# Kernel optimization log

Hardware: AMD Instinct MI355X
Metric: run time of the kernel (lower is better)

## Reference

```python
"""Hybrid autoregressive decoder trunk: DEPTH consecutive layers over the full sequence.

Each layer (all mixers causal, sandwich RMSNorm around every sub-layer):
  x += 0.5 * post(SwiGLU_1(pre(x)))            macaron half-step FFN
  x += post(Mixer_l(pre(x)))                   token mixing
  x += 0.5 * post(SwiGLU_2(pre(x)))            macaron half-step FFN
Even layers: Mixer = [RG-LRU head group | GLA head group] (one combined in-projection,
             concatenated outputs, one out-projection).
Odd layers:  Mixer = [mLSTM head group | multi-scale causal pooling group] (same wiring).

Input  x: (BATCH, SEQ, D_MODEL) float32.  Output: (BATCH, SEQ, D_MODEL).
"""
import jax, jax.numpy as jnp
from jax import lax

D_MODEL = 2048
BATCH = 4
SEQ = 8192
DEPTH = 4

D_MIX = D_MODEL
D_HALF = D_MIX // 2
D_FF = 5632
CONV_W = 4
LRU_HEADS = 8
LRU_HDIM = D_HALF // LRU_HEADS
LRU_C = 8.0
GLA_HEADS = 4
GLA_DK = D_HALF // 2 // GLA_HEADS
GLA_DV = D_HALF // GLA_HEADS
GLA_RANK = 16
GLA_TAU = 16.0
GLA_CHUNK = 64
MLSTM_HEADS = 4
MLSTM_HDIM = D_HALF // MLSTM_HEADS
MLSTM_BLOCK = 4
MLSTM_CHUNK = 64
POOL_WINDOWS = (2, 4, 8, 16)
POOL_GROUPS = 4
POOL_GDIM = D_HALF // POOL_GROUPS
EPS = 1e-6

EVEN_SPLITS = (D_HALF, D_HALF, GLA_HEADS * GLA_DK, GLA_HEADS * GLA_DK,
               GLA_HEADS * GLA_DV, GLA_HEADS * GLA_DV, GLA_RANK)
EVEN_IN = sum(EVEN_SPLITS)
ODD_SPLITS = (D_HALF, D_HALF, D_HALF)
ODD_IN = sum(ODD_SPLITS)
N_EVEN = (DEPTH + 1) // 2
N_ODD = DEPTH // 2


def split_cols(p, sizes):
    idx, acc = [], 0
    for s in sizes[:-1]:
        acc += s
        idx.append(acc)
    return jnp.split(p, idx, axis=-1)


def rmsnorm(x, g):
    xf = x.astype(jnp.float32)
    y = xf * lax.rsqrt(jnp.mean(xf * xf, axis=-1, keepdims=True) + EPS)
    return (y * g.astype(jnp.float32)).astype(x.dtype)


def head_rmsnorm(h, w):
    B, S, H, d = h.shape
    hf = h.astype(jnp.float32)
    hf = hf * lax.rsqrt(jnp.mean(hf * hf, axis=-1, keepdims=True) + EPS)
    return (hf.reshape(B, S, H * d) * w.astype(jnp.float32)).astype(h.dtype)


def swiglu(x, wg, wu, wd):
    return (jax.nn.silu(x @ wg) * (x @ wu)) @ wd


def causal_dwconv(x, w, b):
    C = x.shape[-1]
    y = lax.conv_general_dilated(x, w[:, None, :], window_strides=(1,),
                                 padding=[(w.shape[0] - 1, 0)],
                                 dimension_numbers=('NWC', 'WIO', 'NWC'),
                                 feature_group_count=C)
    return y + b


def blockdiag(x, w):
    B, S, _ = x.shape
    nb, bs, _ = w.shape
    return jnp.einsum('bsgi,gij->bsgj', x.reshape(B, S, nb, bs), w).reshape(B, S, nb * bs)


def rg_lru(xc, wa, ba, wx, bx, lam):
    r = jax.nn.sigmoid((blockdiag(xc, wa) + ba).astype(jnp.float32))
    i = jax.nn.sigmoid((blockdiag(xc, wx) + bx).astype(jnp.float32))
    log_a = -LRU_C * r * jax.nn.softplus(-lam.astype(jnp.float32))
    a = jnp.exp(log_a)
    b_in = jnp.sqrt(-jnp.expm1(2.0 * log_a)) * (i * xc.astype(jnp.float32))

    def combine(left, right):
        a1, b1 = left
        a2, b2 = right
        return a1 * a2, a2 * b1 + b2

    _, h = lax.associative_scan(combine, (a, b_in), axis=1)
    return h


def gla_chunked(q, k, v, log_alpha):
    B, S, H, dk = q.shape
    dv = v.shape[-1]
    L = GLA_CHUNK
    N = S // L

    def to_chunks(t):
        return t.astype(jnp.float32).reshape(B, N, L, H, t.shape[-1]).transpose(1, 0, 3, 2, 4)

    qc = to_chunks(q) * (dk ** -0.5)
    kc, vc, gc = to_chunks(k), to_chunks(v), to_chunks(log_alpha)
    causal = jnp.tril(jnp.ones((L, L), dtype=bool))

    def step(state, inp):
        qi, ki, vi, gi = inp
        bcum = jnp.cumsum(gi, axis=2)
        q_dec = qi * jnp.exp(bcum)
        k_inv = ki * jnp.exp(-bcum)
        scores = jnp.where(causal, jnp.einsum('bhtd,bhsd->bhts', q_dec, k_inv), 0.0)
        o = (jnp.einsum('bhts,bhsv->bhtv', scores, vi)
             + jnp.einsum('bhtd,bhdv->bhtv', q_dec, state))
        b_last = bcum[:, :, -1:, :]
        k_dec = ki * jnp.exp(b_last - bcum)
        new_state = (jnp.exp(b_last[:, :, 0, :])[..., None] * state
                     + jnp.einsum('bhsd,bhsv->bhdv', k_dec, vi))
        return new_state, o

    s0 = jnp.zeros((B, H, dk, dv), jnp.float32)
    _, o = lax.scan(step, s0, (qc, kc, vc, gc))
    return o.transpose(1, 0, 3, 2, 4).reshape(B, S, H, dv)


def mlstm_chunked(q, k, v, i_pre, f_pre):
    B, S, H, dh = q.shape
    L = MLSTM_CHUNK
    N = S // L

    def to_chunks(t):
        return t.astype(jnp.float32).reshape(B, N, L, H, dh).transpose(1, 0, 3, 2, 4)

    def gate_chunks(t):
        return t.astype(jnp.float32).reshape(B, N, L, H).transpose(1, 0, 3, 2)

    qc, vc = to_chunks(q), to_chunks(v)
    kc = to_chunks(k) * (dh ** -0.5)
    ic = gate_chunks(i_pre)
    lfc = jax.nn.log_sigmoid(gate_chunks(f_pre))
    causal = jnp.tril(jnp.ones((L, L), dtype=bool))

    def step(carry, inp):
        C, n, m = carry
        qi, ki, vi, ii, lfi = inp
        bcum = jnp.cumsum(lfi, axis=-1)
        D = bcum[..., :, None] - bcum[..., None, :] + ii[..., None, :]
        D = jnp.where(causal, D, -jnp.inf)
        inter = bcum + m[..., None]
        m_t = jnp.maximum(inter, jnp.max(D, axis=-1))
        W = jnp.exp(D - m_t[..., None])
        inter_w = jnp.exp(inter - m_t)
        qk = jnp.einsum('bhtd,bhsd->bhts', qi, ki) * W
        num = (jnp.einsum('bhts,bhsv->bhtv', qk, vi)
               + inter_w[..., None] * jnp.einsum('bhtd,bhvd->bhtv', qi, C))
        den = jnp.sum(qk, axis=-1) + inter_w * jnp.einsum('bhtd,bhd->bht', qi, n)
        h = num / jnp.maximum(jnp.abs(den), jnp.exp(-m_t))[..., None]
        b_L = bcum[..., -1]
        g = b_L[..., None] - bcum + ii
        m_new = jnp.maximum(b_L + m, jnp.max(g, axis=-1))
        decay = jnp.exp(b_L + m - m_new)
        w_s = jnp.exp(g - m_new[..., None])
        C_new = decay[..., None, None] * C + jnp.einsum('bhs,bhsv,bhsd->bhvd', w_s, vi, ki)
        n_new = decay[..., None] * n + jnp.einsum('bhs,bhsd->bhd', w_s, ki)
        return (C_new, n_new, m_new), h

    init = (jnp.zeros((B, H, dh, dh), jnp.float32),
            jnp.zeros((B, H, dh), jnp.float32),
            jnp.zeros((B, H), jnp.float32))
    _, h = lax.scan(step, init, (qc, kc, vc, ic, lfc))
    return h.transpose(1, 0, 3, 2, 4).reshape(B, S, H, dh)


def multiscale_pool(u, w, scale):
    B, S, _ = u.shape
    ug = u.astype(jnp.float32).reshape(B, S, POOL_GROUPS, POOL_GDIM)
    c0 = jnp.concatenate([jnp.zeros((B, 1, POOL_GROUPS, POOL_GDIM), jnp.float32),
                          jnp.cumsum(ug, axis=1)], axis=1)
    pos = jnp.arange(S)
    outs = []
    for gi, win in enumerate(POOL_WINDOWS):
        cg = c0[:, :, gi]
        lag = jnp.pad(cg, ((0, 0), (win - 1, 0), (0, 0)))[:, :S]
        cnt = jnp.minimum(pos + 1, win).astype(jnp.float32)[None, :, None]
        outs.append((cg[:, 1:] - lag) / cnt - ug[:, :, gi])
    p = jnp.stack(outs, axis=2)
    y = jnp.einsum('bsgi,gij->bsgj', p, w.astype(jnp.float32)).reshape(B, S, D_HALF)
    return (y * scale.astype(jnp.float32)).astype(u.dtype)


def even_mixer(u, w_in, w_out, conv_w, conv_b, wa, ba, wx, bx, lam, g_up, g_b, gla_norm):
    B, S, _ = u.shape
    xb, yb, q, k, v, r, glr = split_cols(u @ w_in, EVEN_SPLITS)
    xc = causal_dwconv(xb, conv_w, conv_b)
    a_out = (rg_lru(xc, wa, ba, wx, bx, lam) * jax.nn.gelu(yb.astype(jnp.float32))).astype(u.dtype)
    log_alpha = jax.nn.log_sigmoid((glr @ g_up + g_b).astype(jnp.float32)) / GLA_TAU
    o = gla_chunked(q.reshape(B, S, GLA_HEADS, GLA_DK), k.reshape(B, S, GLA_HEADS, GLA_DK),
                    v.reshape(B, S, GLA_HEADS, GLA_DV), log_alpha.reshape(B, S, GLA_HEADS, GLA_DK))
    b_out = head_rmsnorm(o.astype(u.dtype), gla_norm) * jax.nn.silu(r)
    return jnp.concatenate([a_out, b_out], axis=-1) @ w_out


def odd_mixer(u, w_in, w_out, conv_w, conv_b, wq, wk, wv, w_if, b_if, skip, mnorm, pool_w, pool_scale):
    B, S, _ = u.shape
    xm, z, pu = split_cols(u @ w_in, ODD_SPLITS)
    xc = jax.nn.silu(causal_dwconv(xm, conv_w, conv_b))
    q = blockdiag(xc, wq)
    k = blockdiag(xc, wk)
    v = blockdiag(xm, wv)
    gates = jnp.concatenate([q, k, v], axis=-1) @ w_if + b_if
    shp = (B, S, MLSTM_HEADS, MLSTM_HDIM)
    h = mlstm_chunked(q.reshape(shp), k.reshape(shp), v.reshape(shp),
                      gates[..., :MLSTM_HEADS], gates[..., MLSTM_HEADS:])
    c_out = jax.nn.sigmoid(z) * (head_rmsnorm(h.astype(u.dtype), mnorm) + skip * xc)
    d_out = multiscale_pool(pu, pool_w, pool_scale)
    return jnp.concatenate([c_out, d_out], axis=-1) @ w_out


def setup_inputs(seed: int = 0) -> dict:
    key = jax.random.key(seed)
    ks = jax.random.split(key, 30)
    f32 = jnp.float32

    def nrm(k, shape, scale):
        return jax.random.normal(k, shape, f32) * scale

    a0 = jax.random.uniform(ks[13], (N_EVEN, D_HALF), f32, 0.9, 0.999)
    p = a0 ** (1.0 / LRU_C)
    lru_lambda = jnp.log(p) - jnp.log1p(-p)
    f_bias = jnp.broadcast_to(jnp.linspace(3.0, 6.0, MLSTM_HEADS, dtype=f32), (N_ODD, MLSTM_HEADS))
    b_if = jnp.concatenate([nrm(ks[25], (N_ODD, MLSTM_HEADS), 0.1),
                            f_bias + nrm(ks[26], (N_ODD, MLSTM_HEADS), 0.1)], axis=-1)
    nb = D_HALF // MLSTM_BLOCK
    return {
        'x': nrm(ks[0], (BATCH, SEQ, D_MODEL), 1.0),
        'norm_g': 1.0 + nrm(ks[1], (DEPTH, 6, D_MODEL), 0.02),
        'ffn_wg': nrm(ks[2], (DEPTH, 2, D_MODEL, D_FF), D_MODEL ** -0.5),
        'ffn_wu': nrm(ks[3], (DEPTH, 2, D_MODEL, D_FF), D_MODEL ** -0.5),
        'ffn_wd': nrm(ks[4], (DEPTH, 2, D_FF, D_MODEL), D_FF ** -0.5),
        'ev_w_in': nrm(ks[5], (N_EVEN, D_MODEL, EVEN_IN), D_MODEL ** -0.5),
        'ev_w_out': nrm(ks[6], (N_EVEN, D_MIX, D_MODEL), D_MIX ** -0.5),
        'lru_conv_w': nrm(ks[7], (N_EVEN, CONV_W, D_HALF), CONV_W ** -0.5),
        'lru_conv_b': nrm(ks[8], (N_EVEN, D_HALF), 0.02),
        'lru_wa': nrm(ks[9], (N_EVEN, LRU_HEADS, LRU_HDIM, LRU_HDIM), LRU_HDIM ** -0.5),
        'lru_ba': nrm(ks[10], (N_EVEN, D_HALF), 0.02),
        'lru_wx': nrm(ks[11], (N_EVEN, LRU_HEADS, LRU_HDIM, LRU_HDIM), LRU_HDIM ** -0.5),
        'lru_bx': nrm(ks[12], (N_EVEN, D_HALF), 0.02),
        'lru_lambda': lru_lambda,
        'gla_w_gate': nrm(ks[14], (N_EVEN, GLA_RANK, GLA_HEADS * GLA_DK), GLA_RANK ** -0.5),
        'gla_b_gate': nrm(ks[15], (N_EVEN, GLA_HEADS * GLA_DK), 0.02),
        'gla_norm': 1.0 + nrm(ks[16], (N_EVEN, GLA_HEADS * GLA_DV), 0.02),
        'od_w_in': nrm(ks[17], (N_ODD, D_MODEL, ODD_IN), D_MODEL ** -0.5),
        'od_w_out': nrm(ks[18], (N_ODD, D_MIX, D_MODEL), D_MIX ** -0.5),
        'mlstm_conv_w': nrm(ks[19], (N_ODD, CONV_W, D_HALF), CONV_W ** -0.5),
        'mlstm_conv_b': nrm(ks[20], (N_ODD, D_HALF), 0.02),
        'mlstm_wq': nrm(ks[21], (N_ODD, nb, MLSTM_BLOCK, MLSTM_BLOCK), MLSTM_BLOCK ** -0.5),
        'mlstm_wk': nrm(ks[22], (N_ODD, nb, MLSTM_BLOCK, MLSTM_BLOCK), MLSTM_BLOCK ** -0.5),
        'mlstm_wv': nrm(ks[23], (N_ODD, nb, MLSTM_BLOCK, MLSTM_BLOCK), MLSTM_BLOCK ** -0.5),
        'mlstm_w_if': nrm(ks[24], (N_ODD, 3 * D_HALF, 2 * MLSTM_HEADS), (3 * D_HALF) ** -0.5),
        'mlstm_b_if': b_if,
        'mlstm_skip': 1.0 + nrm(ks[27], (N_ODD, D_HALF), 0.02),
        'mlstm_norm': 1.0 + nrm(ks[28], (N_ODD, D_HALF), 0.02),
        'pool_w': nrm(ks[29], (N_ODD, POOL_GROUPS, POOL_GDIM, POOL_GDIM), POOL_GDIM ** -0.5),
        'pool_scale': 1.0 + nrm(jax.random.fold_in(ks[29], 1), (N_ODD, D_HALF), 0.02),
    }


def reference(x, norm_g, ffn_wg, ffn_wu, ffn_wd, ev_w_in, ev_w_out, lru_conv_w, lru_conv_b,
              lru_wa, lru_ba, lru_wx, lru_bx, lru_lambda, gla_w_gate, gla_b_gate, gla_norm,
              od_w_in, od_w_out, mlstm_conv_w, mlstm_conv_b, mlstm_wq, mlstm_wk, mlstm_wv,
              mlstm_w_if, mlstm_b_if, mlstm_skip, mlstm_norm, pool_w, pool_scale):
    for layer in range(DEPTH):
        g = norm_g[layer]
        j = layer // 2
        h = swiglu(rmsnorm(x, g[0]), ffn_wg[layer, 0], ffn_wu[layer, 0], ffn_wd[layer, 0])
        x = x + 0.5 * rmsnorm(h, g[1])
        u = rmsnorm(x, g[2])
        if layer % 2 == 0:
            m = even_mixer(u, ev_w_in[j], ev_w_out[j], lru_conv_w[j], lru_conv_b[j],
                           lru_wa[j], lru_ba[j], lru_wx[j], lru_bx[j], lru_lambda[j],
                           gla_w_gate[j], gla_b_gate[j], gla_norm[j])
        else:
            m = odd_mixer(u, od_w_in[j], od_w_out[j], mlstm_conv_w[j], mlstm_conv_b[j],
                          mlstm_wq[j], mlstm_wk[j], mlstm_wv[j], mlstm_w_if[j], mlstm_b_if[j],
                          mlstm_skip[j], mlstm_norm[j], pool_w[j], pool_scale[j])
        x = x + rmsnorm(m, g[3])
        h = swiglu(rmsnorm(x, g[4]), ffn_wg[layer, 1], ffn_wu[layer, 1], ffn_wd[layer, 1])
        x = x + 0.5 * rmsnorm(h, g[5])
    return x
```

## Files before the change

kernel.hip:

```cpp
#include <hip/hip_runtime.h>
#include <cstdio>
#include <cstdint>
__device__ __forceinline__ int otid() { int t = (int)threadIdx.x; asm volatile("" : "+v"(t)); return t; }
__device__ __forceinline__ int obid() { int b = (int)blockIdx.x; asm volatile("" : "+s"(b)); return b; }
namespace pg8 {
#define PG8_LAS __attribute__((address_space(3)))
typedef unsigned short bf16_t;
typedef short bf16x8 __attribute__((ext_vector_type(8)));
typedef float f32x4 __attribute__((ext_vector_type(4)));
typedef unsigned u32x4 __attribute__((ext_vector_type(4)));
constexpr int BM = 256, BK = 64, HALF = 128, HTB = HALF * BK * 2  , STAGE_BYTES = 8 * HTB, NXCD = 8, WGM = 4;

__host__ __device__ __forceinline__ int lds_byte(int r, int c) { const int st = (r >> 4) * 2 + (c >> 5), rr = r & 15, cc = c & 31, ob = rr * 64 + cc * 2; return st * 1024 + (ob ^ (((ob >> 9) & 1) << 5)); }
__host__ __device__ __forceinline__ void stage_rc(int b, int& R, int& C) { const int st = b / 1024, sb = b % 1024, swz = sb ^ (((sb >> 9) & 1) << 5); R = (st >> 1) * 16 + swz / 64; C = (st & 1) * 32 + (swz % 64) / 2; }
__host__ __device__ __forceinline__ int perm32(int rho) { const int n = rho >> 4, i = rho & 15; return 8 * (i >> 2) + 4 * n + (i & 3); }

struct Unit { int pm, pn; };
struct Gemm { const bf16_t* A; const bf16_t* Bt; int M, N, K; };

struct StaticOrder {
    int nM, nN, nwg, G, c, wgm;
    __host__ __device__ void init(int M, int N, int G_, int c_, int wgm_ = WGM) { nM = M / BM; nN = N / BM; nwg = nM * nN; G = G_; c = c_; wgm = wgm_; }
    __host__ __device__ bool next(int i, Unit& u) const {
        const long L = (long)i * G + c; if (L >= nwg) return false;
        int wgid = (int)L; { const int q = nwg / NXCD, r = nwg % NXCD, xcd = wgid % NXCD, off = wgid / NXCD; wgid = (xcd < r ? xcd * (q + 1) : r * (q + 1) + (xcd - r) * q) + off; }
        const int nig = wgm * nN, gid = wgid / nig, fm = gid * wgm, gsz = (nM - fm) < wgm ? (nM - fm) : wgm;
        u.pm = fm + ((wgid % nig) % gsz); u.pn = (wgid % nig) / gsz; return true;
    }
    __device__ __forceinline__ void a_ready(const Unit&) const {}
    __device__ __forceinline__ void done(const Unit&) const {}
};

__device__ __forceinline__ unsigned cvt_pk_bf16(float lo, float hi) { unsigned r; asm volatile("v_cvt_pk_bf16_f32 %0, %1, %2" : "=v"(r) : "v"(lo), "v"(hi)); return r; }
typedef float f32x2 __attribute__((ext_vector_type(2)));
__device__ __forceinline__ float silu_f(float x) { return x * __builtin_amdgcn_rcpf(1.0f + __expf(-x)); }
struct EpiSwiglu {
    static constexpr bool PERM = true, AFTER_DRAIN = false;
    bf16_t* O; int ldc; const float* rs;
    __device__ __forceinline__ void stage(const Unit& u, PG8_LAS unsigned char* area, int wr, int lane) const {
        const float* src = rs + u.pm * BM + wr * 64 + lane;
        __builtin_amdgcn_global_load_lds((const unsigned*)src, (PG8_LAS unsigned*)area, 4, 0, 0);
        __builtin_amdgcn_global_load_lds((const unsigned*)(src + HALF), (PG8_LAS unsigned*)(area + 256), 4, 0, 0);
    }
    __device__ __forceinline__ void operator()(const f32x4 (&acc)[2][2][4][2], const Unit& u, int wr, int wc, int fr, int fq, const PG8_LAS unsigned char* area) const {
        const int row0 = u.pm * BM + wr * 64 + fr, col0 = u.pn * HALF + wc * 32 + 8 * fq; (void)row0;
        bf16_t* const obase = O + (((size_t)u.pm * (ldc / BK) + 2 * u.pn + (wc >> 1)) * BM + wr * 64 + fr) * BK + (wc & 1) * 32 + 8 * fq;
        float rsv[2][4];
#pragma unroll
        for (int ai = 0; ai < 2; ++ai)
#pragma unroll
            for (int m = 0; m < 4; ++m) rsv[ai][m] = *(const PG8_LAS float*)(area + ai * 256 + (m * 16 + fr) * 4);
#pragma unroll
        for (int ai = 0; ai < 2; ++ai)
#pragma unroll
            for (int m = 0; m < 4; ++m) { bf16_t* rowp = obase + (ai * HALF + m * 16) * BK; const float r_ = rsv[ai][m], r2 = r_ * -1.4426950408889634f, rr = r_ * r_;
                const f32x4 t0 = acc[ai][0][m][0] * r2, t1 = acc[ai][0][m][1] * r2;
                f32x4 d0, d1, q0, q1;
#pragma unroll
                for (int i = 0; i < 4; ++i) { d0[i] = __builtin_amdgcn_exp2f(t0[i]); d1[i] = __builtin_amdgcn_exp2f(t1[i]); }
                d0 = d0 + 1.0f; d1 = d1 + 1.0f;
#pragma unroll
                for (int i = 0; i < 4; ++i) { q0[i] = __builtin_amdgcn_rcpf(d0[i]); q1[i] = __builtin_amdgcn_rcpf(d1[i]); }
                const f32x4 o0 = (acc[ai][0][m][0] * acc[ai][1][m][0]) * rr * q0, o1 = (acc[ai][0][m][1] * acc[ai][1][m][1]) * rr * q1;
                u32x4 w; w.x = cvt_pk_bf16(o0[0], o0[1]); w.y = cvt_pk_bf16(o0[2], o0[3]); w.z = cvt_pk_bf16(o1[0], o1[1]); w.w = cvt_pk_bf16(o1[2], o1[3]);
                *(u32x4*)rowp = w; }
    }
};
struct EpiBf16P {
    static constexpr bool PERM = true, AFTER_DRAIN = false;
    bf16_t* O; int ldc; const float* rs;
    __device__ __forceinline__ void stage(const Unit& u, PG8_LAS unsigned char* area, int wr, int lane) const {
        if (rs) { const float* src = rs + u.pm * BM + wr * 64 + lane;
            __builtin_amdgcn_global_load_lds((const unsigned*)src, (PG8_LAS unsigned*)area, 4, 0, 0);
            __builtin_amdgcn_global_load_lds((const unsigned*)(src + HALF), (PG8_LAS unsigned*)(area + 256), 4, 0, 0); }
    }
    __device__ __forceinline__ void operator()(const f32x4 (&acc)[2][2][4][2], const Unit& u, int wr, int wc, int fr, int fq, const PG8_LAS unsigned char* area) const {
        const int row0 = u.pm * BM + wr * 64 + fr, col0 = u.pn * BM + wc * 32 + 8 * fq;
        float rsv[2][4];
#pragma unroll
        for (int ai = 0; ai < 2; ++ai)
#pragma unroll
            for (int m = 0; m < 4; ++m) rsv[ai][m] = rs ? *(const PG8_LAS float*)(area + ai * 256 + (m * 16 + fr) * 4) : 1.0f;
#pragma unroll
        for (int ai = 0; ai < 2; ++ai)
#pragma unroll
            for (int m = 0; m < 4; ++m) { bf16_t* rowp = O + (size_t)(row0 + ai * HALF + m * 16) * ldc + col0; const float r_ = rsv[ai][m];
#pragma unroll
                for (int bj = 0; bj < 2; ++bj) { const f32x4 v0 = acc[ai][bj][m][0] * r_, v1 = acc[ai][bj][m][1] * r_;
                    u32x4 w; w.x = cvt_pk_bf16(v0[0], v0[1]); w.y = cvt_pk_bf16(v0[2], v0[3]); w.z = cvt_pk_bf16(v1[0], v1[1]); w.w = cvt_pk_bf16(v1[2], v1[3]);
                    *(u32x4*)(rowp + bj * HALF) = w; } }
    }
};

template <class Epi, class Sched, bool ALIGN_EPI = false, bool SP2 = false, bool ABLK = false, bool BBLK = false>
__device__ __forceinline__ void gemm_phase(PG8_LAS unsigned char* lds, const Gemm g, const Sched& S, const Epi& E) {
    const int tid = otid(), wid = __builtin_amdgcn_readfirstlane(tid >> 6), lane = tid & 63, wr = wid >> 2, wc = wid & 3, fr = lane & 15, fq = lane >> 4;
    const int K = g.K, nt = K / BK;
    unsigned voffA[2], voffB[2];
#pragma unroll
    for (int i = 0; i < 2; ++i) { int R, C; stage_rc(tid * 16 + i * 8192, R, C); const int Rb = Epi::PERM ? ((R & ~31) + perm32(R & 31)) : R;
        voffA[i] = ABLK ? (unsigned)(R * BK + C) * 2u : (unsigned)(R * K + C) * 2u; voffB[i] = BBLK ? (unsigned)(Rb * BK + C) * 2u : (unsigned)(Rb * K + C) * 2u; }
    const size_t kstepB = BBLK ? (size_t)BM * BK * 2 : (size_t)(BK * 2), kstepA = ABLK ? (size_t)BM * BK * 2 : (size_t)(BK * 2);
    const size_t hstepB = BBLK ? (size_t)HALF * BK * 2 : (size_t)HALF * K * 2, hstepA = ABLK ? (size_t)HALF * BK * 2 : (size_t)HALF * K * 2;
    const size_t tstep = (size_t)BM * K * 2;
    const unsigned ldsw = (unsigned)wid * 1024u;
    const int aoff = lds_byte(wr * 64 + fr, fq * 8), boff = lds_byte(wc * 32 + fr, fq * 8);
#define PG8_SA(b, h) (((b) * 2 + (h)) * HTB)
#define PG8_SB(b, h) ((4 + (b) * 2 + (h)) * HTB)
#define PG8_STAGE(bufoff, gbase, voff) do { _Pragma("unroll") for (int _i = 0; _i < 2; ++_i) \
        __builtin_amdgcn_global_load_lds((const unsigned*)((const char*)(gbase) + (voff)[_i]), (PG8_LAS unsigned*)(lds + (bufoff) + ldsw + _i * 8192), 16, 0, 0); } while (0)
#define PG8_LDA(dst, b, h) do { _Pragma("unroll") for (int m = 0; m < 4; ++m) _Pragma("unroll") for (int k = 0; k < 2; ++k) dst[m][k] = *(const PG8_LAS bf16x8*)(lds + PG8_SA(b, h) + aoff + m * 2048 + k * 1024); } while (0)
#define PG8_LDB(dst, b, h) do { _Pragma("unroll") for (int n = 0; n < 2; ++n) _Pragma("unroll") for (int k = 0; k < 2; ++k) dst[n][k] = *(const PG8_LAS bf16x8*)(lds + PG8_SB(b, h) + boff + n * 2048 + k * 1024); } while (0)
#define PG8_MMA(ai, bj, At, Bt) do { __builtin_amdgcn_s_setprio(1); _Pragma("unroll") for (int m = 0; m < 4; ++m) _Pragma("unroll") for (int n = 0; n < 2; ++n) _Pragma("unroll") for (int k = 0; k < 2; ++k) \
        acc[ai][bj][m][n] = __builtin_amdgcn_mfma_f32_16x16x32_bf16(Bt[n][k], At[m][k], acc[ai][bj][m][n], 0, 0, 0); __builtin_amdgcn_s_setprio(0); } while (0)
#define PG8_WAIT_V(n) asm volatile("s_waitcnt vmcnt(" #n ")" ::: "memory")
#define PG8_WAIT_L(n) asm volatile("s_waitcnt lgkmcnt(" #n ")" ::: "memory")
#define PG8_BAR __builtin_amdgcn_s_barrier()
#define PG8_SCHED __builtin_amdgcn_sched_barrier(0)
    Unit cur, nxt; int ui = 0;
    if (!S.next(0, cur)) return;
    f32x4 acc[2][2][4][2];
#pragma unroll
    for (int a = 0; a < 2; ++a)
#pragma unroll
        for (int b = 0; b < 2; ++b)
#pragma unroll
            for (int m = 0; m < 4; ++m)
#pragma unroll
                for (int n = 0; n < 2; ++n) acc[a][b][m][n] = (f32x4){0.f, 0.f, 0.f, 0.f};
    bf16x8 At[4][2], B0[2][2], B1[2][2];
    const char* cA = (const char*)g.A + (size_t)cur.pm * tstep; const char* cB = (const char*)g.Bt + (size_t)cur.pn * tstep;
    S.a_ready(cur);
    if constexpr (SP2) {
        PG8_STAGE(PG8_SB(0, 0), cB, voffB); PG8_STAGE(PG8_SB(0, 1), cB + hstepB, voffB); PG8_STAGE(PG8_SA(0, 0), cA, voffA); PG8_STAGE(PG8_SA(0, 1), cA + hstepA, voffA);
        if (wr == 1) PG8_BAR;
        PG8_WAIT_V(2); PG8_BAR;
        PG8_STAGE(PG8_SB(1, 0), cB + kstepB, voffB); PG8_STAGE(PG8_SA(1, 0), cA + kstepA, voffA); PG8_STAGE(PG8_SB(1, 1), cB + hstepB + kstepB, voffB);
        PG8_WAIT_V(6); PG8_BAR;
    } else {
        PG8_STAGE(PG8_SB(0, 0), cB, voffB); PG8_STAGE(PG8_SA(0, 0), cA, voffA); PG8_STAGE(PG8_SB(0, 1), cB + hstepB, voffB); PG8_STAGE(PG8_SA(0, 1), cA + hstepA, voffA);
        if (wr == 1) PG8_BAR;
        PG8_WAIT_V(4); PG8_BAR;
        PG8_STAGE(PG8_SB(1, 0), cB + kstepB, voffB); PG8_STAGE(PG8_SA(1, 0), cA + kstepA, voffA); PG8_STAGE(PG8_SB(1, 1), cB + hstepB + kstepB, voffB);
        PG8_WAIT_V(6); PG8_BAR;
    }
    for (;;) {
        const bool has_next = S.next(ui + 1, nxt);
        PG8_LAS unsigned char* const rs_area = lds + STAGE_BYTES + wid * 512;
        E.stage(cur, rs_area, wr, lane);
        const char* nA = has_next ? (const char*)g.A + (size_t)nxt.pm * tstep : cA; const char* nB = has_next ? (const char*)g.Bt + (size_t)nxt.pn * tstep : cB;
        for (int t = 0; t < nt; t += 2) {
            const bool last = (t == nt - 2);
            const char* a1 = cA + (size_t)(t + 1) * kstepA;
            const char* a2 = last ? nA : cA + (size_t)(t + 2) * kstepA; const char* b2 = last ? nB : cB + (size_t)(t + 2) * kstepB;
            const char* a3 = a2 + kstepA; const char* b3 = b2 + kstepB;
            if (last && has_next) S.a_ready(nxt);
            if constexpr (SP2) {
            PG8_LDB(B0, 0, 0); PG8_LDB(B1, 0, 1); PG8_SCHED; PG8_LDA(At, 0, 0); PG8_STAGE(PG8_SA(1, 1), a1 + hstepA, voffA);
            PG8_WAIT_V(8); PG8_WAIT_L(0); PG8_BAR; PG8_MMA(0, 0, At, B0); PG8_MMA(0, 1, At, B1); PG8_BAR; PG8_SCHED;
            PG8_LDA(At, 0, 1); PG8_STAGE(PG8_SB(0, 0), b2, voffB); PG8_STAGE(PG8_SB(0, 1), b2 + hstepB, voffB); PG8_STAGE(PG8_SA(0, 0), a2, voffA);
            PG8_WAIT_V(8); PG8_WAIT_L(0); PG8_BAR; PG8_MMA(1, 0, At, B0); PG8_MMA(1, 1, At, B1); PG8_BAR; PG8_SCHED;
            PG8_LDB(B0, 1, 0); PG8_LDB(B1, 1, 1); PG8_SCHED; PG8_LDA(At, 1, 0); PG8_STAGE(PG8_SA(0, 1), a2 + hstepA, voffA);
            PG8_WAIT_V(8); PG8_WAIT_L(0); PG8_BAR; PG8_MMA(0, 0, At, B0); PG8_MMA(0, 1, At, B1); PG8_BAR; PG8_SCHED;
            PG8_LDA(At, 1, 1); PG8_STAGE(PG8_SB(1, 0), b3, voffB); PG8_STAGE(PG8_SB(1, 1), b3 + hstepB, voffB); PG8_STAGE(PG8_SA(1, 0), a3, voffA);
            PG8_WAIT_V(8); PG8_WAIT_L(0); PG8_BAR; PG8_MMA(1, 0, At, B0); PG8_MMA(1, 1, At, B1); PG8_BAR; PG8_SCHED;
            } else {
            PG8_LDB(B0, 0, 0); PG8_SCHED; PG8_LDA(At, 0, 0); PG8_STAGE(PG8_SA(1, 1), a1 + hstepA, voffA);
            PG8_WAIT_L(8); PG8_BAR; PG8_WAIT_L(0); PG8_MMA(0, 0, At, B0); PG8_BAR; PG8_SCHED;
            PG8_LDB(B1, 0, 1); PG8_STAGE(PG8_SB(0, 0), b2, voffB);
            PG8_BAR; PG8_WAIT_L(0); PG8_MMA(0, 1, At, B1); PG8_BAR;
            PG8_LDA(At, 0, 1); PG8_STAGE(PG8_SA(0, 0), a2, voffA);
            PG8_BAR; PG8_WAIT_L(0); PG8_MMA(1, 0, At, B0); PG8_BAR; PG8_SCHED;
            PG8_STAGE(PG8_SB(0, 1), b2 + hstepB, voffB);
            PG8_WAIT_V(6); PG8_BAR; PG8_MMA(1, 1, At, B1); PG8_BAR;
            PG8_LDB(B0, 1, 0); PG8_SCHED; PG8_LDA(At, 1, 0); PG8_STAGE(PG8_SA(0, 1), a2 + hstepA, voffA);
            PG8_WAIT_L(8); PG8_BAR; PG8_WAIT_L(0); PG8_MMA(0, 0, At, B0); PG8_BAR; PG8_SCHED;
            PG8_LDB(B1, 1, 1); PG8_STAGE(PG8_SB(1, 0), b3, voffB);
            PG8_BAR; PG8_WAIT_L(0); PG8_MMA(0, 1, At, B1); PG8_BAR;
            PG8_LDA(At, 1, 1); PG8_STAGE(PG8_SA(1, 0), a3, voffA);
            PG8_BAR; PG8_WAIT_L(0); PG8_MMA(1, 0, At, B0); PG8_BAR; PG8_SCHED;
            PG8_STAGE(PG8_SB(1, 1), b3 + hstepB, voffB);
            PG8_WAIT_V(6); PG8_BAR; PG8_MMA(1, 1, At, B1); PG8_BAR;
            }
        }
        if constexpr (ALIGN_EPI) { if (wr == 0) PG8_BAR; }
        if constexpr (!Epi::AFTER_DRAIN) { E(acc, cur, wr, wc, fr, fq, rs_area); S.done(cur); }
        if (!has_next) break;
#pragma unroll
        for (int a = 0; a < 2; ++a)
#pragma unroll
            for (int b = 0; b < 2; ++b)
#pragma unroll
                for (int m = 0; m < 4; ++m)
#pragma unroll
                    for (int n = 0; n < 2; ++n) acc[a][b][m][n] = (f32x4){0.f, 0.f, 0.f, 0.f};
        cur = nxt; cA = nA; cB = nB; ++ui;
        if constexpr (ALIGN_EPI) { if (wr == 1) PG8_BAR; }
    }
    PG8_WAIT_V(0);
    if constexpr (!ALIGN_EPI) { if (wr == 0) PG8_BAR; }
    PG8_BAR;
    if constexpr (Epi::AFTER_DRAIN) { E.fused(acc, cur, wr, wc, fr, fq, lds, wid, lane); S.done(cur); }
#undef PG8_SA
#undef PG8_SB
#undef PG8_STAGE
#undef PG8_LDA
#undef PG8_LDB
#undef PG8_MMA
#undef PG8_WAIT_V
#undef PG8_WAIT_L
#undef PG8_BAR
#undef PG8_SCHED
}
}

#define LAS __attribute__((address_space(3)))
using pg8::bf16_t; using pg8::bf16x8; using pg8::f32x4; using pg8::u32x4;
typedef unsigned u32x2 __attribute__((ext_vector_type(2)));

constexpr int BATCH = 4, SEQ = 8192, DM = 2048, DFF = 5632, M = BATCH * SEQ, NCH = SEQ / 64, DEPTH = 4;
constexpr int EV_N = 5136, EV_NP = 5376, OD_N = 3072;
constexpr float EPS = 1e-6f;
constexpr int NTHREADS = 512, NWAVES = 8, LDS_BYTES = 147456;
#ifndef WGM_FFN1
#define WGM_FFN1 4
#endif
#ifndef WGM_FFN2
#define WGM_FFN2 4
#endif
#ifndef WGM_MIN
#define WGM_MIN 4
#endif
#ifndef WGM_MOUT
#define WGM_MOUT 4
#endif
#ifndef FFN_SPLIT
#define FFN_SPLIT 1
#endif

constexpr size_t MiB = (size_t)1 << 20;
constexpr size_t WS_CTL = 0;
constexpr size_t WS_W1A = 1 * MiB;
constexpr size_t WS_W1B = 45 * MiB;
constexpr size_t WS_W2A = 89 * MiB;
constexpr size_t WS_W2B = 111 * MiB;
constexpr size_t WS_WIN = 133 * MiB;
constexpr size_t WS_WOUT = 154 * MiB;
constexpr size_t WS_WAT = 162 * MiB;
constexpr size_t WS_WXT = WS_WAT + 262144;
constexpr size_t WS_POOLT = WS_WAT + 524288;
constexpr size_t WS_U = 163 * MiB;
constexpr size_t WS_HB = 291 * MiB;
constexpr size_t WS_HO = 643 * MiB;
constexpr size_t WS_MX = WS_HO;
constexpr size_t WS_S = 1290 * MiB;
constexpr size_t WS_XB = 1306 * MiB;
constexpr size_t WS_RS = 1434 * MiB;
constexpr size_t WS_END = 1435 * MiB;
constexpr size_t WS_UG = WS_MX, WS_SS = WS_MX + 256 * MiB, WS_BC = WS_MX + 384 * MiB, WS_HLOC = WS_MX + 448 * MiB, WS_APROD = WS_MX + 512 * MiB;
constexpr size_t WS_UM = WS_MX, WS_CS = WS_MX + 256 * MiB, WS_XC = WS_MX + 512 * MiB, WS_Q = WS_MX + 576 * MiB;
constexpr size_t WS_V = WS_HB + 192 * MiB, WS_KB = WS_HB + 256 * MiB;
constexpr size_t WS_CARA = WS_S, WS_CARH = WS_S + 2 * MiB, WS_DEC = WS_S + 4 * MiB, WS_GATES = WS_S + 5 * MiB, WS_SC = WS_S + 6 * MiB, WS_MS = WS_S + 7 * MiB, WS_NU = WS_S + 8 * MiB, WS_NS = WS_S + 10 * MiB;

enum { I_X = 0, I_NORMG, I_WG, I_WU, I_WD, I_EVIN, I_EVOUT, I_LCW, I_LCB, I_LWA, I_LBA, I_LWX, I_LBX, I_LLAM, I_GWG, I_GBG, I_GNORM,
       I_ODIN, I_ODOUT, I_MCW, I_MCB, I_MWQ, I_MWK, I_MWV, I_MWIF, I_MBIF, I_MSKIP, I_MNORM, I_POOLW, I_POOLS };

struct KP { const float* in[30]; float* out; unsigned char* ws; };
#define GP(T, off) ((T*)(p.ws + (off)))

__device__ __forceinline__ float bf2f(bf16_t b) { return __uint_as_float(((unsigned)b) << 16); }
__device__ __forceinline__ float bflo(unsigned w) { return __uint_as_float(w << 16); }
__device__ __forceinline__ float bfhi(unsigned w) { return __uint_as_float(w & 0xffff0000u); }
__device__ __forceinline__ bf16_t f2bf(float f) { unsigned u = __float_as_uint(f); u += 0x7fffu + ((u >> 16) & 1u); return (bf16_t)(u >> 16); }
__device__ __forceinline__ unsigned pk2(float lo, float hi) { return (unsigned)f2bf(lo) | ((unsigned)f2bf(hi) << 16); }
__device__ __forceinline__ float wave_sum(float v) {
#pragma unroll
    for (int o = 1; o < 64; o <<= 1) v += __shfl_xor(v, o);
    return v;
}
__device__ __forceinline__ float wave_max(float v) {
#pragma unroll
    for (int o = 1; o < 64; o <<= 1) v = fmaxf(v, __shfl_xor(v, o));
    return v;
}
__device__ __forceinline__ float sigmoid_f(float x) { return 1.0f / (1.0f + __expf(-x)); }
__device__ __forceinline__ float logsigmoid_f(float x) { return fminf(x, 0.0f) - __logf(1.0f + __expf(-fabsf(x))); }
__device__ __forceinline__ float one_minus_exp_f(float x) { const float ser = -x * (1.0f + x * (0.5f + x * (0.16666667f + x * (0.041666668f + x * 0.008333334f)))); return x > -0.25f ? ser : 1.0f - __expf(x); }
__device__ __forceinline__ float gelu_tanh_f(float x) { const float y = 0.7978845608028654f * (x + 0.044715f * x * x * x); const float t = 1.0f - 2.0f / (__expf(2.0f * y) + 1.0f); return 0.5f * x * (1.0f + t); }
#define MFMA16(a, b, c) __builtin_amdgcn_mfma_f32_16x16x32_bf16((a), (b), (c), 0, 0, 0)
__device__ __forceinline__ bf16x8 lds_frag(const LAS bf16_t* base, int ld, int r0, int k0, int lane) { return *(const LAS bf16x8*)(base + (r0 + (lane & 15)) * ld + k0 + (lane >> 4) * 8); }
__device__ __forceinline__ bf16x8 glb_frag(const bf16_t* base, int ld, int r0, int k0, int lane) { return *(const bf16x8*)(base + (size_t)(r0 + (lane & 15)) * ld + k0 + (lane >> 4) * 8); }
#define F4ZERO ((f32x4){0.f, 0.f, 0.f, 0.f})
typedef short s16x4 __attribute__((ext_vector_type(4)));
__device__ __forceinline__ bf16x8 tr_frag(const LAS bf16_t* base, int ld, int kA, int kB, int n0, int lane) {
    const int q = (lane >> 2) & 3, pp = lane & 3;
    const s16x4 lo = __builtin_amdgcn_ds_read_tr16_b64_v4i16((LAS s16x4*)(base + (kA + q) * ld + n0 + 4 * pp));
    const s16x4 hi = __builtin_amdgcn_ds_read_tr16_b64_v4i16((LAS s16x4*)(base + (kB + q) * ld + n0 + 4 * pp));
    return __builtin_shufflevector(lo, hi, 0, 1, 2, 3, 4, 5, 6, 7);
}
__device__ __forceinline__ bf16x8 lds_frag_perm(const LAS bf16_t* base, int ld, int r0, int k0, int lane) {
    const LAS bf16_t* pr = base + (r0 + (lane & 15)) * ld + k0 + 4 * (lane >> 4);
    const s16x4 lo = *(const LAS s16x4*)pr, hi = *(const LAS s16x4*)(pr + 16);
    return __builtin_shufflevector(lo, hi, 0, 1, 2, 3, 4, 5, 6, 7);
}

struct WItem { const float* W; bf16_t* WT; const float* gk; int K, N, k0, n0, drow0; bool big; };
__device__ __forceinline__ WItem w_item(const KP& p, int l, int it) {
    const int j = l >> 1; const bool even = (l & 1) == 0;
    constexpr int FI = (DM / 64) * (DFF / 64);
    const int n_in = even ? (DM / 64) * ((EV_N + 63) / 64) : (DM / 64) * (OD_N / 64), n_out = (DM / 64) * (DM / 64);
    WItem w; w.gk = nullptr; w.big = true; int mode = 0, r;
    if (it < 6 * FI) { const int mtx = it / FI; r = it % FI; const int s = mtx / 3, kind = mtx % 3; const size_t wo = (size_t)(l * 2 + s) * DM * DFF;
        if (kind == 0) { w.W = p.in[I_WG] + wo; w.K = DM; w.N = DFF; w.WT = GP(bf16_t, s ? WS_W1B : WS_W1A); mode = 1; w.gk = p.in[I_NORMG] + (size_t)(l * 6 + (s ? 4 : 0)) * DM; }
        else if (kind == 1) { w.W = p.in[I_WU] + wo; w.K = DM; w.N = DFF; w.WT = GP(bf16_t, s ? WS_W1B : WS_W1A); mode = 2; w.gk = p.in[I_NORMG] + (size_t)(l * 6 + (s ? 4 : 0)) * DM; }
        else { w.W = p.in[I_WD] + wo; w.K = DFF; w.N = DM; w.WT = GP(bf16_t, s ? WS_W2B : WS_W2A); } }
    else { r = it - 6 * FI;
        if (r < n_in) { w.K = DM; w.WT = GP(bf16_t, WS_WIN); w.gk = p.in[I_NORMG] + (size_t)(l * 6 + 2) * DM; if (even) { w.W = p.in[I_EVIN] + (size_t)j * DM * EV_N; w.N = EV_N; } else { w.W = p.in[I_ODIN] + (size_t)j * DM * OD_N; w.N = OD_N; } }
        else if (r < n_in + n_out) { r -= n_in; w.K = DM; w.N = DM; w.WT = GP(bf16_t, WS_WOUT); w.W = (even ? p.in[I_EVOUT] : p.in[I_ODOUT]) + (size_t)j * DM * DM; }
        else { r -= n_in + n_out; w.big = false;
            if (even) { const int mi = r >> 2; r &= 3; w.K = 128; w.N = 128; const int hd = mi & 7; w.W = (mi < 8 ? p.in[I_LWA] : p.in[I_LWX]) + (size_t)(j * 8 + hd) * 16384; w.WT = GP(bf16_t, mi < 8 ? WS_WAT : WS_WXT) + hd * 16384; }
            else { const int g = r >> 4; r &= 15; w.K = 256; w.N = 256; w.W = p.in[I_POOLW] + (size_t)(j * 4 + g) * 65536; w.WT = GP(bf16_t, WS_POOLT) + g * 65536; } } }
    const int nkb = w.K >> 6, nbi = r / nkb, kb = r % nkb;
    w.n0 = nbi * 64; w.k0 = kb * 64; w.drow0 = mode == 0 ? w.n0 : ((w.n0 >> 7) * 256 + (w.n0 & 127) + (mode == 2 ? 128 : 0));
    return w;
}
__device__ __forceinline__ void tr_load(const WItem& w, f32x4 (&v)[16], float& gl, int lane) {
    const int r4 = lane >> 4, c16 = lane & 15, nl = w.n0 + 4 * c16; const bool ok = nl < w.N;
    gl = w.gk ? w.gk[w.k0 + lane] : 1.0f;
    const float* src = w.W + (size_t)(w.k0 + r4) * w.N + nl; const size_t step = (size_t)4 * w.N;
#pragma unroll
    for (int i = 0; i < 16; ++i) { v[i] = ok ? __builtin_nontemporal_load((const f32x4*)src) : F4ZERO; src += step; asm volatile("" : "+v"(src)); }
}
__device__ __forceinline__ void tr_store(const WItem& w, const f32x4 (&v)[16], float gl, LAS float* scr, int lane) {
    const int r4 = lane >> 4, c16 = lane & 15;
#pragma unroll
    for (int i = 0; i < 16; ++i) { const float gg = __shfl(gl, 4 * i + r4); LAS float* d = scr + (4 * i + r4) * 65 + 4 * c16; d[0] = v[i][0] * gg; d[1] = v[i][1] * gg; d[2] = v[i][2] * gg; d[3] = v[i][3] * gg; }
    asm volatile("s_waitcnt lgkmcnt(0)" ::: "memory");
    const int c = lane & 7;
#pragma unroll
    for (int jj = 0; jj < 8; ++jj) { const int nn = (lane >> 3) + 8 * jj; const LAS float* s = scr + (8 * c) * 65 + nn;
        u32x4 o; o.x = pk2(s[0 * 65], s[1 * 65]); o.y = pk2(s[2 * 65], s[3 * 65]); o.z = pk2(s[4 * 65], s[5 * 65]); o.w = pk2(s[6 * 65], s[7 * 65]);
        if (w.n0 + nn < w.N) { const int dr = w.drow0 + nn; bf16_t* dst = w.big ? w.WT + ((((size_t)(dr >> 8) * (w.K >> 6) + (w.k0 >> 6)) * 256 + (dr & 255)) << 6) + 8 * c : w.WT + (size_t)dr * w.K + w.k0 + 8 * c; asm volatile("global_store_dwordx4 %0, %1, off sc1\n\ts_nop 1" :: "v"(dst), "v"(o) : "memory"); } }
    asm volatile("s_waitcnt lgkmcnt(0)" ::: "memory");
}
__device__ __forceinline__ void ph_weights(const KP& p, int l, LAS unsigned char* lds) {
    const int tid = otid(), lane = tid & 63, wave = tid >> 6;
    LAS float* scr = (LAS float*)(lds + wave * 16640);
    const int gw = obid() * NWAVES + wave, NGW = gridDim.x * NWAVES;
    const bool even = (l & 1) == 0;
    constexpr int FI = (DM / 64) * (DFF / 64);
    const int n_in = even ? (DM / 64) * ((EV_N + 63) / 64) : (DM / 64) * (OD_N / 64), n_out = (DM / 64) * (DM / 64);
    const int total = 6 * FI + n_in + n_out + 64;
    f32x4 v[16]; float gl = 1.0f;
    if (gw < total) { const WItem w0 = w_item(p, l, gw); tr_load(w0, v, gl, lane); }
    for (int it = gw; it < total; it += NGW) {
        const int itn = it + NGW; f32x4 vn[16]; float gln = 1.0f;
        if (itn < total) { const WItem wn = w_item(p, l, itn); tr_load(wn, vn, gln, lane); }
        { const WItem wc = w_item(p, l, it); tr_store(wc, v, gl, scr, lane); }
        gl = gln;
#pragma unroll
        for (int i = 0; i < 16; ++i) v[i] = vn[i];
    }
    if (even) {
        bf16_t* pz = GP(bf16_t, WS_WIN) + (size_t)(EV_N >> 8) * DM * 256; constexpr int per_kt = (256 - (EV_N & 255)) * 64 * 2 / 16;
        for (int i = obid() * NTHREADS + tid; i < (DM / 64) * per_kt; i += gridDim.x * NTHREADS) { const int kt = i / per_kt, o = i % per_kt; ((u32x4*)(pz + ((size_t)kt * 256 + (EV_N & 255)) * 64))[o] = (u32x4){0u, 0u, 0u, 0u}; }
    }
}

constexpr int Q_FI = (DM / 64) * (DFF / 64), Q_NOUT = (DM / 64) * (DM / 64), CW_QCTR = 8192;
__device__ __forceinline__ int q_nin(int l) { return (l & 1) ? (DM / 64) * (OD_N / 64) : (DM / 64) * ((EV_N + 63) / 64); }
__device__ __forceinline__ int q_total(int l, int part) { return part == 0 ? 3 * Q_FI + q_nin(l) + 64 : 3 * Q_FI + Q_NOUT; }
__device__ __forceinline__ int q_map(int l, int part, int q) {
    const int nin = q_nin(l);
    if (part == 0) return q < 3 * Q_FI ? q : (q < 3 * Q_FI + nin ? 6 * Q_FI + (q - 3 * Q_FI) : 6 * Q_FI + nin + Q_NOUT + (q - 3 * Q_FI - nin));
    return q < 3 * Q_FI ? 3 * Q_FI + q : 6 * Q_FI + nin + (q - 3 * Q_FI);
}
__device__ __forceinline__ bool fill_step(const KP& p, int l, int part, LAS unsigned char* lds) {
    if (l < 0 || l >= DEPTH) return false;
    const int tid = otid(), lane = tid & 63, wave = __builtin_amdgcn_readfirstlane(tid >> 6);
    LAS float* scr = (LAS float*)(lds + wave * 16640);
    const int total = q_total(l, part), home = (obid() + wave) & 7;
    unsigned* ctr0 = (unsigned*)(p.ws + WS_CTL) + CW_QCTR + (size_t)((l * 2 + part) * 8) * 64;
    for (int k = 0; k < 8; ++k) { const int sh = (home + k) & 7, cnt = (total - sh + 7) >> 3; unsigned* ctr = ctr0 + sh * 64;
        if ((int)__builtin_amdgcn_readfirstlane(__hip_atomic_load(ctr, __ATOMIC_RELAXED, __HIP_MEMORY_SCOPE_AGENT)) >= cnt) continue;
        unsigned jq = 0u; if (lane == 0) jq = __hip_atomic_fetch_add(ctr, 1u, __ATOMIC_RELAXED, __HIP_MEMORY_SCOPE_AGENT);
        jq = (unsigned)__builtin_amdgcn_readfirstlane((int)jq);
        if ((int)jq >= cnt) continue;
        const WItem w = w_item(p, l, q_map(l, part, (int)jq * 8 + sh)); f32x4 v[16]; float gl; tr_load(w, v, gl, lane); tr_store(w, v, gl, scr, lane);
        return true; }
    return false;
}
__device__ __forceinline__ void ph_weights_drain(const KP& p, int l, int part, LAS unsigned char* lds) {
    while (fill_step(p, l, part, lds)) {}
    if (part == 0 && (l & 1) == 0) {
        const int tid = otid(); bf16_t* pz = GP(bf16_t, WS_WIN) + (size_t)(EV_N >> 8) * DM * 256; constexpr int per_kt = (256 - (EV_N & 255)) * 64 * 2 / 16;
        for (int i = obid() * NTHREADS + tid; i < (DM / 64) * per_kt; i += gridDim.x * NTHREADS) { const int kt = i / per_kt, o = i % per_kt; ((u32x4*)(pz + ((size_t)kt * 256 + (EV_N & 255)) * 64))[o] = (u32x4){0u, 0u, 0u, 0u}; }
    }
}
__device__ __forceinline__ void ph_weights_part(const KP& p, int l, int part, LAS unsigned char* lds) {
    const int tid = otid(), lane = tid & 63, wave = tid >> 6;
    LAS float* scr = (LAS float*)(lds + wave * 16640);
    const int gw = obid() * NWAVES + wave, NGW = gridDim.x * NWAVES, total = q_total(l, part);
    for (int q = gw; q < total; q += NGW) { const WItem w = w_item(p, l, q_map(l, part, q)); f32x4 v[16]; float gl; tr_load(w, v, gl, lane); tr_store(w, v, gl, scr, lane); }
    if (part == 0 && (l & 1) == 0) {
        bf16_t* pz = GP(bf16_t, WS_WIN) + (size_t)(EV_N >> 8) * DM * 256; constexpr int per_kt = (256 - (EV_N & 255)) * 64 * 2 / 16;
        for (int i = obid() * NTHREADS + tid; i < (DM / 64) * per_kt; i += gridDim.x * NTHREADS) { const int kt = i / per_kt, o = i % per_kt; ((u32x4*)(pz + ((size_t)kt * 256 + (EV_N & 255)) * 64))[o] = (u32x4){0u, 0u, 0u, 0u}; }
    }
}

#define XB_OFF(r, lane) ((((size_t)((r) >> 8) * 32 + ((lane) >> 3)) * 256 + ((r) & 255)) * 64 + 8 * ((lane) & 7))
#define XB_JSTEP (8 * 256 * 64 / 8)
__device__ __forceinline__ size_t mix_off(int r, int c) { return ((((size_t)(r >> 8) * 32 + (c >> 6)) * 256 + (r & 255)) << 6) + (c & 63); }
__device__ __forceinline__ void ph_norm0(const float* xin, bf16_t* xb, float* rsq) {
    const int tid = otid(), lane = tid & 63, wave = tid >> 6;
    const int gw = obid() * NWAVES + wave, NGW = gridDim.x * NWAVES;
    f32x4 vn[8];
    if (gw < M) { const f32x4* xr = (const f32x4*)(xin + (size_t)gw * DM) + 2 * lane;
#pragma unroll
        for (int jx = 0; jx < 4; ++jx) { vn[2 * jx] = __builtin_nontemporal_load(xr + 128 * jx); vn[2 * jx + 1] = __builtin_nontemporal_load(xr + 128 * jx + 1); } }
    for (int row = gw; row < M; row += NGW) {
        f32x4 v[8]; float ss = 0.f;
#pragma unroll
        for (int jx = 0; jx < 8; ++jx) v[jx] = vn[jx];
        const int nrow = row + NGW;
        if (nrow < M) { const f32x4* xr = (const f32x4*)(xin + (size_t)nrow * DM) + 2 * lane;
#pragma unroll
            for (int jx = 0; jx < 4; ++jx) { vn[2 * jx] = __builtin_nontemporal_load(xr + 128 * jx); vn[2 * jx + 1] = __builtin_nontemporal_load(xr + 128 * jx + 1); } }
#pragma unroll
        for (int jx = 0; jx < 8; ++jx) ss += (v[jx][0] * v[jx][0] + v[jx][1] * v[jx][1]) + (v[jx][2] * v[jx][2] + v[jx][3] * v[jx][3]);
        ss = wave_sum(ss); if (lane == 0) rsq[row] = rsqrtf(ss * (1.0f / DM) + EPS);
        u32x4* xo = (u32x4*)(xb + XB_OFF(row, lane));
#pragma unroll
        for (int jx = 0; jx < 4; ++jx) { const f32x4 a = v[2 * jx], c = v[2 * jx + 1]; xo[XB_JSTEP * jx] = (u32x4){pk2(a[0], a[1]), pk2(a[2], a[3]), pk2(c[0], c[1]), pk2(c[2], c[3])}; }
    }
}
__device__ __forceinline__ void ph_norm(const bf16_t* xin, const bf16_t* h, float scale, const float* ga, bf16_t* xout16, float* xout32, float* rsq) {
    const int tid = otid(), lane = tid & 63, wave = tid >> 6;
    const int gw = obid() * NWAVES + wave, NGW = gridDim.x * NWAVES;
    u32x4 xn[4], hn[4];
    if (gw < M) { const u32x4* xr = (const u32x4*)(xin + XB_OFF(gw, lane)); const u32x4* hr = (const u32x4*)(h + (size_t)gw * DM) + lane;
#pragma unroll
        for (int jx = 0; jx < 4; ++jx) { xn[jx] = xr[XB_JSTEP * jx]; hn[jx] = __builtin_nontemporal_load(hr + 64 * jx); } }
    for (int row = gw; row < M; row += NGW) {
        u32x4 xw[4], hw[4];
#pragma unroll
        for (int jx = 0; jx < 4; ++jx) { xw[jx] = xn[jx]; hw[jx] = hn[jx]; }
        const int nrow = row + NGW;
        if (nrow < M) { const u32x4* xr = (const u32x4*)(xin + XB_OFF(nrow, lane)); const u32x4* hr = (const u32x4*)(h + (size_t)nrow * DM) + lane;
#pragma unroll
            for (int jx = 0; jx < 4; ++jx) { xn[jx] = xr[XB_JSTEP * jx]; hn[jx] = __builtin_nontemporal_load(hr + 64 * jx); } }
        float hv[32]; float ss = 0.f;
#pragma unroll
        for (int jx = 0; jx < 4; ++jx) { const unsigned w4[4] = {hw[jx].x, hw[jx].y, hw[jx].z, hw[jx].w};
#pragma unroll
            for (int e = 0; e < 4; ++e) { const float a = bflo(w4[e]), c = bfhi(w4[e]); hv[8 * jx + 2 * e] = a; hv[8 * jx + 2 * e + 1] = c; ss += a * a + c * c; } }
        ss = wave_sum(ss); const float rsh = rsqrtf(ss * (1.0f / DM) + EPS) * scale;
        float xv[32]; float s2 = 0.f;
#pragma unroll
        for (int jx = 0; jx < 4; ++jx) { const unsigned w4[4] = {xw[jx].x, xw[jx].y, xw[jx].z, xw[jx].w}; const f32x4 g0 = ((const f32x4*)ga)[128 * jx + 2 * lane], g1 = ((const f32x4*)ga)[128 * jx + 2 * lane + 1];
            const float g8[8] = {g0[0], g0[1], g0[2], g0[3], g1[0], g1[1], g1[2], g1[3]};
#pragma unroll
            for (int e = 0; e < 4; ++e) { const float a = bflo(w4[e]) + hv[8 * jx + 2 * e] * g8[2 * e] * rsh, c = bfhi(w4[e]) + hv[8 * jx + 2 * e + 1] * g8[2 * e + 1] * rsh; xv[8 * jx + 2 * e] = a; xv[8 * jx + 2 * e + 1] = c; s2 += a * a + c * c; } }
        s2 = wave_sum(s2); if (lane == 0) rsq[row] = rsqrtf(s2 * (1.0f / DM) + EPS);
        if (xout16) { u32x4* xo = (u32x4*)(xout16 + XB_OFF(row, lane));
#pragma unroll
            for (int jx = 0; jx < 4; ++jx) xo[XB_JSTEP * jx] = (u32x4){pk2(xv[8 * jx], xv[8 * jx + 1]), pk2(xv[8 * jx + 2], xv[8 * jx + 3]), pk2(xv[8 * jx + 4], xv[8 * jx + 5]), pk2(xv[8 * jx + 6], xv[8 * jx + 7])}; }
        if (xout32) { f32x4* xo = (f32x4*)(xout32 + (size_t)row * DM) + 2 * lane;
#pragma unroll
            for (int jx = 0; jx < 4; ++jx) { xo[128 * jx] = (f32x4){xv[8 * jx], xv[8 * jx + 1], xv[8 * jx + 2], xv[8 * jx + 3]}; xo[128 * jx + 1] = (f32x4){xv[8 * jx + 4], xv[8 * jx + 5], xv[8 * jx + 6], xv[8 * jx + 7]}; } }
    }
}

struct LruC { bf16x8 fa[4], fx[4]; float w0, w1, w2, w3, cb, ba, bx, sp; };
struct LruPre { u32x4 rv[3]; };
__device__ __forceinline__ void lru_local_consts(const KP& p, LruC& C, int j, int hd, int tid) {
    const int lane = tid & 63, wave = tid >> 6, c0 = hd * 128, ccq = c0 + (tid & 127), cj = c0 + wave * 16 + (lane & 15);
    const bf16_t* waT = GP(const bf16_t, WS_WAT) + (size_t)hd * 16384; const bf16_t* wxT = GP(const bf16_t, WS_WXT) + (size_t)hd * 16384;
#pragma unroll
    for (int ks = 0; ks < 4; ++ks) { C.fa[ks] = glb_frag(waT, 128, wave * 16, ks * 32, lane); C.fx[ks] = glb_frag(wxT, 128, wave * 16, ks * 32, lane); }
    const float* cw = p.in[I_LCW] + (size_t)j * 4096; C.w0 = cw[ccq]; C.w1 = cw[1024 + ccq]; C.w2 = cw[2048 + ccq]; C.w3 = cw[3072 + ccq]; C.cb = p.in[I_LCB][j * 1024 + ccq];
    C.ba = p.in[I_LBA][j * 1024 + cj]; C.bx = p.in[I_LBX][j * 1024 + cj]; C.sp = log1pf(__expf(-p.in[I_LLAM][j * 1024 + cj]));
#pragma unroll
    for (int ks = 0; ks < 4; ++ks) { asm volatile("" : "+v"(C.fa[ks])); asm volatile("" : "+v"(C.fx[ks])); }
    asm volatile("" : "+v"(C.w0), "+v"(C.w1), "+v"(C.w2), "+v"(C.w3), "+v"(C.cb), "+v"(C.ba), "+v"(C.bx), "+v"(C.sp));
}
__device__ __forceinline__ void lru_local_load(const KP& p, LruPre& P, int b, int n, int hd, int tid) {
    const bf16_t* Z = GP(const bf16_t, WS_HB); const int row0 = b * SEQ + n * 64, c0 = hd * 128;
#pragma unroll
    for (int k = 0; k < 3; ++k) { const int idx = tid + NTHREADS * k, rr = idx >> 4, sg = idx & 15; P.rv[k] = (u32x4){0u, 0u, 0u, 0u};
        if (idx < 67 * 16 && n * 64 + rr - 3 >= 0) P.rv[k] = *(const u32x4*)(Z + (size_t)(row0 + rr - 3) * EV_NP + c0 + sg * 8); }
}
__device__ __forceinline__ void lru_local_unit(const KP& p, const LruC& C, int b, int n, int hd, LAS unsigned char* lds, LruPre& pre, bool has_next, int b2, int n2, int hd2) {
    const int tid = otid(), lane = tid & 63, wave = __builtin_amdgcn_readfirstlane(tid >> 6);
    LAS bf16_t* A = (LAS bf16_t*)lds;
    LAS bf16_t* Rw = (LAS bf16_t*)(lds + 17408);
    LAS float* LA = (LAS float*)(lds + 35840); LAS float* BI = (LAS float*)(lds + 69632); LAS float* SEG = (LAS float*)(lds + 103424);
    const int row0 = b * SEQ + n * 64, c0 = hd * 128;
    const int cq = tid & 127, q = tid >> 7, ccq = c0 + cq;
    const float w0 = C.w0, w1 = C.w1, w2 = C.w2, w3 = C.w3, cb = C.cb;
    const int jj = wave * 16 + (lane & 15);
    const float ba = C.ba, bx = C.bx;
#pragma unroll
    for (int k = 0; k < 3; ++k) { const int idx = tid + NTHREADS * k, rr = idx >> 4, sg = idx & 15; if (idx < 67 * 16) *(LAS u32x4*)(Rw + rr * 136 + sg * 8) = pre.rv[k]; }
    if (has_next) lru_local_load(p, pre, b2, n2, hd2, tid);
    __syncthreads();
    { const int t0 = q * 16; float x3 = bf2f(Rw[t0 * 136 + cq]), x2 = bf2f(Rw[(t0 + 1) * 136 + cq]), x1 = bf2f(Rw[(t0 + 2) * 136 + cq]);
#pragma unroll
      for (int i = 0; i < 16; ++i) { const int t = t0 + i; const float xv = bf2f(Rw[(t + 3) * 136 + cq]); A[t * 136 + cq] = f2bf(w0 * x3 + w1 * x2 + w2 * x1 + w3 * xv + cb); x3 = x2; x2 = x1; x1 = xv; } }
    __syncthreads();
    { f32x4 aa[4], ax[4];
#pragma unroll
      for (int tt = 0; tt < 4; ++tt) { aa[tt] = F4ZERO; ax[tt] = F4ZERO; }
#pragma unroll
      for (int ks = 0; ks < 4; ++ks)
#pragma unroll
          for (int tt = 0; tt < 4; ++tt) { const bf16x8 af = lds_frag(A, 136, tt * 16, ks * 32, lane); aa[tt] = MFMA16(af, C.fa[ks], aa[tt]); ax[tt] = MFMA16(af, C.fx[ks], ax[tt]); }
      const float sp = C.sp;
#pragma unroll
      for (int tt = 0; tt < 4; ++tt)
#pragma unroll
          for (int i = 0; i < 4; ++i) { const int t = tt * 16 + (lane >> 4) * 4 + i; const float r = sigmoid_f(aa[tt][i] + ba), ig = sigmoid_f(ax[tt][i] + bx);
              const float la = -8.0f * r * sp, xcv = bf2f(A[t * 136 + jj]); LA[t * 132 + jj] = la; BI[t * 132 + jj] = sqrtf(one_minus_exp_f(2.0f * la)) * ig * xcv; } }
    __syncthreads();
    { const int t0 = q * 16; float cs = 0.f, h = 0.f; float hs[16], cc_[16];
#pragma unroll
      for (int i = 0; i < 16; ++i) { const float la = LA[(t0 + i) * 132 + cq]; cs += la; h = __expf(la) * h + BI[(t0 + i) * 132 + cq]; hs[i] = h; cc_[i] = cs; }
      SEG[(q * 128 + cq) * 2] = cs; SEG[(q * 128 + cq) * 2 + 1] = h;
      __syncthreads();
      float Hs = 0.f, Cs = 0.f;
      for (int q2 = 0; q2 < q; ++q2) { const float a = SEG[(q2 * 128 + cq) * 2], hh = SEG[(q2 * 128 + cq) * 2 + 1]; Hs = __expf(a) * Hs + hh; Cs += a; }
#pragma unroll
      for (int i = 0; i < 16; ++i) { const int t = t0 + i; A[t * 136 + cq] = f2bf(hs[i] + __expf(cc_[i]) * Hs); Rw[t * 136 + cq] = f2bf(__expf(cc_[i] + Cs)); }
      if (q == 3) { const size_t ci = (size_t)(b * NCH + n) * 1024 + ccq; GP(float, WS_CARA)[ci] = __expf(cc_[15] + Cs); GP(float, WS_CARH)[ci] = hs[15] + __expf(cc_[15]) * Hs; } }
    __syncthreads();
    { const int t = tid >> 3, sg = tid & 7; const LAS u32x4* sh = (const LAS u32x4*)(A + t * 136 + sg * 16); const LAS u32x4* sa = (const LAS u32x4*)(Rw + t * 136 + sg * 16);
      u32x4* dh = (u32x4*)(GP(bf16_t, WS_HLOC) + (size_t)(row0 + t) * 1024 + c0 + sg * 16); u32x4* da = (u32x4*)(GP(bf16_t, WS_APROD) + (size_t)(row0 + t) * 1024 + c0 + sg * 16);
      dh[0] = sh[0]; dh[1] = sh[1]; da[0] = sa[0]; da[1] = sa[1]; }
    __syncthreads();
}

struct GlaUC { float gu[16], gb; };
struct GlaUPre { u32x4 k[2], v[4], g; };
__device__ __forceinline__ void gla_u_consts(const KP& p, GlaUC& C, int j, int h, int tid) {
#pragma unroll
    for (int r = 0; r < 16; ++r) C.gu[r] = p.in[I_GWG][(size_t)(j * 16 + r) * 512 + h * 128 + (tid & 127)];
    C.gb = p.in[I_GBG][j * 512 + h * 128 + (tid & 127)];
#pragma unroll
    for (int r = 0; r < 16; ++r) asm volatile("" : "+v"(C.gu[r]));
    asm volatile("" : "+v"(C.gb));
}
__device__ __forceinline__ void gla_u_load(const KP& p, GlaUPre& P, int b, int n, int h, int tid) {
    const bf16_t* Z = GP(const bf16_t, WS_HB); const int row0 = b * SEQ + n * 64;
    const int t = tid >> 3, sg = tid & 7; const bf16_t* zr = Z + (size_t)(row0 + t) * EV_NP;
    const u32x4* sk = (const u32x4*)(zr + 2560 + h * 128 + sg * 16); const u32x4* sv = (const u32x4*)(zr + 3072 + h * 256 + sg * 32);
    P.k[0] = sk[0]; P.k[1] = sk[1]; P.v[0] = sv[0]; P.v[1] = sv[1]; P.v[2] = sv[2]; P.v[3] = sv[3];
    if (tid < 128) { const int t2 = tid >> 1, half = tid & 1; P.g = *(const u32x4*)(Z + (size_t)(row0 + t2) * EV_NP + 5120 + half * 8); }
}
__device__ __forceinline__ void gla_u_unit(const KP& p, const GlaUC& C, int b, int n, int h, LAS unsigned char* lds, GlaUPre& pre, bool has_next, int b2, int n2, int h2) {
    const int tid = otid(), lane = tid & 63, wave = __builtin_amdgcn_readfirstlane(tid >> 6), g4 = lane >> 4;
    LAS bf16_t* Kr = (LAS bf16_t*)lds; LAS bf16_t* Vs = (LAS bf16_t*)(lds + 17408); LAS float* SEG = (LAS float*)(lds + 51200); LAS float* GLR = (LAS float*)(lds + 53248);
    const int ug = (b * NCH + n) * 4 + h;
    { const int t = tid >> 3, sg = tid & 7;
      LAS u32x4* dk = (LAS u32x4*)(Kr + t * 136 + sg * 16); dk[0] = pre.k[0]; dk[1] = pre.k[1];
      LAS u32x4* dv = (LAS u32x4*)(Vs + t * 264 + sg * 32); dv[0] = pre.v[0]; dv[1] = pre.v[1]; dv[2] = pre.v[2]; dv[3] = pre.v[3];
      if (tid < 128) { const int t2 = tid >> 1, half = tid & 1; const u32x4 w = pre.g; LAS float* gd = GLR + t2 * 16 + half * 8;
          gd[0] = bflo(w.x); gd[1] = bfhi(w.x); gd[2] = bflo(w.y); gd[3] = bfhi(w.y); gd[4] = bflo(w.z); gd[5] = bfhi(w.z); gd[6] = bflo(w.w); gd[7] = bfhi(w.w); } }
    if (has_next) gla_u_load(p, pre, b2, n2, h2, tid);
    const float gb = C.gb;
    __syncthreads();
    { const int d = tid & 127, q = tid >> 7;
      float lc[16]; float cs = 0.f;
#pragma unroll
      for (int i = 0; i < 16; ++i) { const int t = q * 16 + i; float pa = gb;
#pragma unroll
          for (int r = 0; r < 16; ++r) pa += GLR[t * 16 + r] * C.gu[r];
          cs += logsigmoid_f(pa) * 0.0625f; lc[i] = cs; }
      SEG[q * 128 + d] = cs;
      __syncthreads();
      float pref = 0.f, blast = 0.f;
#pragma unroll
      for (int q2 = 0; q2 < 4; ++q2) { const float s = SEG[q2 * 128 + d]; if (q2 < q) pref += s; blast += s; }
      float* bcg = GP(float, WS_BC) + (size_t)ug * 8192;
#pragma unroll
      for (int i = 0; i < 16; ++i) { const int t = q * 16 + i; const float bc = pref + lc[i]; const float kv = bf2f(Kr[t * 136 + d]); Kr[t * 136 + d] = f2bf(kv * __expf(blast - bc)); bcg[t * 128 + d] = bc; }
      if (q == 0) GP(float, WS_DEC)[(size_t)ug * 128 + d] = __expf(blast); }
    __syncthreads();
    { bf16x8 a[2];
#pragma unroll
      for (int ks = 0; ks < 2; ++ks) a[ks] = tr_frag(Kr, 136, 32 * ks + 8 * g4, 32 * ks + 8 * g4 + 4, 16 * wave, lane);
      u32x2* ug_ = (u32x2*)GP(bf16_t, WS_UG) + (size_t)ug * 8192 + (size_t)(wave * 16) * 64 + lane;
#pragma unroll 4
      for (int jt = 0; jt < 16; ++jt) { const bf16x8 b0 = tr_frag(Vs, 264, 8 * g4, 8 * g4 + 4, 16 * jt, lane), b1 = tr_frag(Vs, 264, 32 + 8 * g4, 36 + 8 * g4, 16 * jt, lane);
          f32x4 acc = MFMA16(a[0], b0, F4ZERO); acc = MFMA16(a[1], b1, acc); u32x2 w; w.x = pk2(acc[0], acc[1]); w.y = pk2(acc[2], acc[3]); ug_[jt * 64] = w; } }
    __syncthreads();
}

__device__ __forceinline__ void ph_gla_state(const KP& p) {
    const int tid = otid(); const int G = gridDim.x;
    const u32x2* UG = (const u32x2*)GP(const bf16_t, WS_UG); const float* DEC = GP(const float, WS_DEC); u32x2* SS = (u32x2*)GP(bf16_t, WS_SS);
    for (int gi = obid() * NTHREADS + tid; gi < BATCH * 4 * 8192; gi += G * NTHREADS) {
        const int bh = gi >> 13, e = gi & 8191, b = bh >> 2, h = bh & 3, d0 = 16 * (e >> 10) + 4 * ((e & 63) >> 4);
        const size_t ug0 = (size_t)(b * NCH * 4 + h);
        f32x4 S = F4ZERO;
        for (int n0 = 0; n0 < NCH; n0 += 8) {
            u32x2 U[8]; f32x4 dv[8];
#pragma unroll
            for (int k = 0; k < 8; ++k) { const size_t ug = ug0 + (size_t)(n0 + k) * 4; U[k] = __builtin_nontemporal_load(UG + ug * 8192 + e); dv[k] = *(const f32x4*)(DEC + ug * 128 + d0); }
#pragma unroll
            for (int k = 0; k < 8; ++k) { const size_t ug = ug0 + (size_t)(n0 + k) * 4; u32x2 w; w.x = pk2(S[0], S[1]); w.y = pk2(S[2], S[3]); __builtin_nontemporal_store(w, SS + ug * 8192 + e); S = S * dv[k] + (f32x4){bflo(U[k].x), bfhi(U[k].x), bflo(U[k].y), bfhi(U[k].y)}; }
        }
    }
}

struct TilesGLA { u32x4 q[2], k[2], v[4]; f32x4 c[4]; };
__device__ __forceinline__ void gla_out_load(const KP& p, TilesGLA& T, int b, int n, int h, int tid) {
    const int t_ = tid >> 3, sg = tid & 7, row0 = b * SEQ + n * 64, ug = (b * NCH + n) * 4 + h; const bf16_t* zr = GP(const bf16_t, WS_HB) + (size_t)(row0 + t_) * EV_NP;
    const u32x4* sq = (const u32x4*)(zr + 2048 + h * 128 + sg * 16); const u32x4* sk = (const u32x4*)(zr + 2560 + h * 128 + sg * 16); const u32x4* sv = (const u32x4*)(zr + 3072 + h * 256 + sg * 32);
    const f32x4* sb = (const f32x4*)(GP(const float, WS_BC) + (size_t)ug * 8192 + t_ * 128 + sg * 16);
    T.q[0] = sq[0]; T.q[1] = sq[1]; T.k[0] = sk[0]; T.k[1] = sk[1];
#pragma unroll
    for (int c = 0; c < 4; ++c) { T.v[c] = sv[c]; T.c[c] = sb[c]; }
}
__device__ __forceinline__ void gla_out_unit(const KP& p, int j, int b, int n, int h, LAS unsigned char* lds, TilesGLA& pre, bool has_next, int b2, int n2, int h2) {
    const int tid = otid(), lane = tid & 63, wave = __builtin_amdgcn_readfirstlane(tid >> 6), g4 = lane >> 4;
    LAS bf16_t* Qd = (LAS bf16_t*)lds; LAS bf16_t* Ki = (LAS bf16_t*)(lds + 17408); LAS bf16_t* Vs = (LAS bf16_t*)(lds + 34816); LAS bf16_t* Ps = (LAS bf16_t*)(lds + 68608); LAS float* RSs = (LAS float*)(lds + 77824); LAS float* OST = (LAS float*)lds;
    const bf16_t* Z = GP(const bf16_t, WS_HB);
    const int row0 = b * SEQ + n * 64, ug = (b * NCH + n) * 4 + h;
    const int t_ = tid >> 3, sg = tid & 7; const bf16_t* zr = Z + (size_t)(row0 + t_) * EV_NP;
    u32x4 rr[4]; u32x2 sf[2][8];
    { const u32x4 q0 = pre.q[0], q1 = pre.q[1], k0 = pre.k[0], k1 = pre.k[1], v0 = pre.v[0], v1 = pre.v[1], v2 = pre.v[2], v3 = pre.v[3]; const f32x4 c0 = pre.c[0], c1 = pre.c[1], c2 = pre.c[2], c3 = pre.c[3];
      { const u32x2* SS = (const u32x2*)GP(const bf16_t, WS_SS) + (size_t)ug * 8192 + lane;
#pragma unroll
        for (int j2 = 0; j2 < 2; ++j2)
#pragma unroll
            for (int dt = 0; dt < 8; ++dt) sf[j2][dt] = SS[(dt * 16 + 2 * wave + j2) * 64]; }
      { const u32x4* sr = (const u32x4*)(zr + 4096 + h * 256 + sg * 32); rr[0] = sr[0]; rr[1] = sr[1]; rr[2] = sr[2]; rr[3] = sr[3]; }
      LAS u32x4* dv = (LAS u32x4*)(Vs + t_ * 264 + sg * 32); dv[0] = v0; dv[1] = v1; dv[2] = v2; dv[3] = v3;
      const unsigned qw[8] = {q0.x, q0.y, q0.z, q0.w, q1.x, q1.y, q1.z, q1.w}, kw[8] = {k0.x, k0.y, k0.z, k0.w, k1.x, k1.y, k1.z, k1.w};
      const float bc[16] = {c0[0], c0[1], c0[2], c0[3], c1[0], c1[1], c1[2], c1[3], c2[0], c2[1], c2[2], c2[3], c3[0], c3[1], c3[2], c3[3]};
      unsigned qo[8], ko[8];
#pragma unroll
      for (int e = 0; e < 8; ++e) { const float e0 = __expf(bc[2 * e]), e1 = __expf(bc[2 * e + 1]);
          qo[e] = pk2(bflo(qw[e]) * 0.08838834764831845f * e0, bfhi(qw[e]) * 0.08838834764831845f * e1); ko[e] = pk2(bflo(kw[e]) * __builtin_amdgcn_rcpf(e0), bfhi(kw[e]) * __builtin_amdgcn_rcpf(e1)); }
      LAS u32x4* dq = (LAS u32x4*)(Qd + t_ * 136 + sg * 16); dq[0] = (u32x4){qo[0], qo[1], qo[2], qo[3]}; dq[1] = (u32x4){qo[4], qo[5], qo[6], qo[7]};
      LAS u32x4* dk = (LAS u32x4*)(Ki + t_ * 136 + sg * 16); dk[0] = (u32x4){ko[0], ko[1], ko[2], ko[3]}; dk[1] = (u32x4){ko[4], ko[5], ko[6], ko[7]}; }
    if (has_next) gla_out_load(p, pre, b2, n2, h2, tid);
    __syncthreads();
    { const int tt = wave >> 1, stb = (wave & 1) * 2; f32x4 acc[2] = {F4ZERO, F4ZERO};
      if (stb <= tt) {
#pragma unroll
          for (int ks = 0; ks < 4; ++ks) { const bf16x8 a = lds_frag(Qd, 136, tt * 16, ks * 32, lane);
#pragma unroll
              for (int s2 = 0; s2 < 2; ++s2) acc[s2] = MFMA16(a, lds_frag(Ki, 136, (stb + s2) * 16, ks * 32, lane), acc[s2]); } }
#pragma unroll
      for (int s2 = 0; s2 < 2; ++s2)
#pragma unroll
          for (int i = 0; i < 4; ++i) { const int t = tt * 16 + g4 * 4 + i, s = (stb + s2) * 16 + (lane & 15); Ps[t * 72 + s] = (s <= t) ? f2bf(acc[s2][i]) : (bf16_t)0; } }
    __syncthreads();
    f32x4 o[2][4];
#pragma unroll
    for (int j2 = 0; j2 < 2; ++j2)
#pragma unroll
        for (int tt = 0; tt < 4; ++tt) o[j2][tt] = F4ZERO;
#pragma unroll
    for (int k2 = 0; k2 < 2; ++k2) { bf16x8 bfr[4];
#pragma unroll
        for (int tt = 0; tt < 4; ++tt) bfr[tt] = lds_frag(Ps, 72, 16 * tt, 32 * k2, lane);
#pragma unroll
        for (int j2 = 0; j2 < 2; ++j2) { const bf16x8 a = tr_frag(Vs, 264, 32 * k2 + 8 * g4, 32 * k2 + 8 * g4 + 4, 16 * (2 * wave + j2), lane);
#pragma unroll
            for (int tt = 0; tt < 4; ++tt) o[j2][tt] = MFMA16(a, bfr[tt], o[j2][tt]); } }
#pragma unroll
    for (int ks = 0; ks < 4; ++ks) { bf16x8 bfr[4];
#pragma unroll
        for (int tt = 0; tt < 4; ++tt) bfr[tt] = lds_frag_perm(Qd, 136, 16 * tt, 32 * ks, lane);
#pragma unroll
        for (int j2 = 0; j2 < 2; ++j2) { const u32x4 w = {sf[j2][2 * ks].x, sf[j2][2 * ks].y, sf[j2][2 * ks + 1].x, sf[j2][2 * ks + 1].y}; const bf16x8 a = __builtin_bit_cast(bf16x8, w);
#pragma unroll
            for (int tt = 0; tt < 4; ++tt) o[j2][tt] = MFMA16(a, bfr[tt], o[j2][tt]); } }
#pragma unroll
    for (int tt = 0; tt < 4; ++tt) { float ss = 0.f;
#pragma unroll
        for (int j2 = 0; j2 < 2; ++j2) ss += (o[j2][tt][0] * o[j2][tt][0] + o[j2][tt][1] * o[j2][tt][1]) + (o[j2][tt][2] * o[j2][tt][2] + o[j2][tt][3] * o[j2][tt][3]);
        ss += __shfl_xor(ss, 16); ss += __shfl_xor(ss, 32);
        if (lane < 16) RSs[wave * 64 + 16 * tt + lane] = ss; }
    __syncthreads();
#pragma unroll
    for (int tt = 0; tt < 4; ++tt) { const int t = 16 * tt + (lane & 15); float tot = 0.f;
#pragma unroll
        for (int w2 = 0; w2 < 8; ++w2) tot += RSs[w2 * 64 + t];
        const float rs = rsqrtf(tot * (1.0f / 256.0f) + EPS);
#pragma unroll
        for (int j2 = 0; j2 < 2; ++j2) *(LAS f32x4*)(OST + t * 260 + 16 * (2 * wave + j2) + 4 * g4) = o[j2][tt] * rs; }
    __syncthreads();
    { const f32x4* gn = (const f32x4*)(p.in[I_GNORM] + j * 1024 + h * 256 + sg * 32);
      u32x4* dst = (u32x4*)(GP(bf16_t, WS_U) + mix_off(row0 + t_, 1024 + h * 256 + sg * 32));
#pragma unroll
      for (int c = 0; c < 4; ++c) { const u32x4 rw = rr[c]; const f32x4 oa = *(const LAS f32x4*)(OST + t_ * 260 + sg * 32 + 8 * c), ob = *(const LAS f32x4*)(OST + t_ * 260 + sg * 32 + 8 * c + 4), ga = gn[2 * c], gb = gn[2 * c + 1];
          u32x4 w; w.x = pk2(oa[0] * ga[0] * pg8::silu_f(bflo(rw.x)), oa[1] * ga[1] * pg8::silu_f(bfhi(rw.x))); w.y = pk2(oa[2] * ga[2] * pg8::silu_f(bflo(rw.y)), oa[3] * ga[3] * pg8::silu_f(bfhi(rw.y)));
          w.z = pk2(ob[0] * gb[0] * pg8::silu_f(bflo(rw.z)), ob[1] * gb[1] * pg8::silu_f(bfhi(rw.z))); w.w = pk2(ob[2] * gb[2] * pg8::silu_f(bflo(rw.w)), ob[3] * gb[3] * pg8::silu_f(bfhi(rw.w)));
          dst[c] = w; } }
    __syncthreads();
}

__device__ __forceinline__ void lru_fix_unit(const KP& p, int b, int np, LAS unsigned char* lds) {
    const int tid = otid(); const int c8 = tid & 127, c = 8 * c8, rq = tid >> 7;
    LAS float* CQ = (LAS float*)lds;
    const float* CA = GP(const float, WS_CARA) + (size_t)b * NCH * 1024 + c; const float* CH = GP(const float, WS_CARH) + (size_t)b * NCH * 1024 + c;
    float H[8];
    { const int nprev = 2 * np, per = (nprev + 3) >> 2, lo = rq * per, hi = (lo + per < nprev) ? lo + per : nprev;
      float Aq[8], Hq[8];
#pragma unroll
      for (int e = 0; e < 8; ++e) { Aq[e] = 1.f; Hq[e] = 0.f; }
      for (int n0 = lo; n0 < hi; n0 += 8) {
          f32x4 a[8][2], hh[8][2];
#pragma unroll
          for (int k = 0; k < 8; ++k) { const bool ok = n0 + k < hi; const size_t o = (size_t)(ok ? n0 + k : 0) * 1024;
              a[k][0] = *(const f32x4*)(CA + o); a[k][1] = *(const f32x4*)(CA + o + 4); hh[k][0] = *(const f32x4*)(CH + o); hh[k][1] = *(const f32x4*)(CH + o + 4);
              if (!ok) { a[k][0] = (f32x4){1.f, 1.f, 1.f, 1.f}; a[k][1] = a[k][0]; hh[k][0] = F4ZERO; hh[k][1] = F4ZERO; } }
#pragma unroll
          for (int k = 0; k < 8; ++k)
#pragma unroll
              for (int e = 0; e < 8; ++e) { Hq[e] = a[k][e >> 2][e & 3] * Hq[e] + hh[k][e >> 2][e & 3]; Aq[e] *= a[k][e >> 2][e & 3]; }
      }
      LAS f32x4* dq = (LAS f32x4*)(CQ + (rq * 128 + c8) * 16);
      dq[0] = (f32x4){Aq[0], Aq[1], Aq[2], Aq[3]}; dq[1] = (f32x4){Aq[4], Aq[5], Aq[6], Aq[7]}; dq[2] = (f32x4){Hq[0], Hq[1], Hq[2], Hq[3]}; dq[3] = (f32x4){Hq[4], Hq[5], Hq[6], Hq[7]};
      __syncthreads();
#pragma unroll
      for (int e = 0; e < 8; ++e) H[e] = 0.f;
#pragma unroll
      for (int q2 = 0; q2 < 4; ++q2) { const LAS f32x4* sq = (const LAS f32x4*)(CQ + (q2 * 128 + c8) * 16); const f32x4 a0 = sq[0], a1 = sq[1], h0 = sq[2], h1 = sq[3];
#pragma unroll
          for (int e = 0; e < 4; ++e) { H[e] = a0[e] * H[e] + h0[e]; H[4 + e] = a1[e] * H[4 + e] + h1[e]; } }
      __syncthreads(); }
    for (int half = 0; half < 2; ++half) { const int n = 2 * np + half, row0 = b * SEQ + n * 64 + rq * 16;
        const bf16_t* hl = GP(const bf16_t, WS_HLOC) + (size_t)row0 * 1024 + c; const bf16_t* ap = GP(const bf16_t, WS_APROD) + (size_t)row0 * 1024 + c;
        const bf16_t* yb = GP(const bf16_t, WS_HB) + (size_t)row0 * EV_NP + 1024 + c; bf16_t* mix = GP(bf16_t, WS_U);
        const f32x4 an0 = *(const f32x4*)(CA + (size_t)n * 1024), an1 = *(const f32x4*)(CA + (size_t)n * 1024 + 4), hn0 = *(const f32x4*)(CH + (size_t)n * 1024), hn1 = *(const f32x4*)(CH + (size_t)n * 1024 + 4);
        for (int t0 = 0; t0 < 16; t0 += 8) {
            u32x4 wh[8], wa[8], wy[8];
#pragma unroll
            for (int k = 0; k < 8; ++k) { wh[k] = *(const u32x4*)(hl + (size_t)(t0 + k) * 1024); wa[k] = *(const u32x4*)(ap + (size_t)(t0 + k) * 1024); wy[k] = *(const u32x4*)(yb + (size_t)(t0 + k) * EV_NP); }
#pragma unroll
            for (int k = 0; k < 8; ++k) { const unsigned h4[4] = {wh[k].x, wh[k].y, wh[k].z, wh[k].w}, a4[4] = {wa[k].x, wa[k].y, wa[k].z, wa[k].w}, y4[4] = {wy[k].x, wy[k].y, wy[k].z, wy[k].w}; unsigned o4[4];
#pragma unroll
                for (int e = 0; e < 4; ++e) { const float h0 = bflo(h4[e]) + bflo(a4[e]) * H[2 * e], h1 = bfhi(h4[e]) + bfhi(a4[e]) * H[2 * e + 1]; o4[e] = pk2(h0 * gelu_tanh_f(bflo(y4[e])), h1 * gelu_tanh_f(bfhi(y4[e]))); }
                *(u32x4*)(mix + mix_off(row0 + t0 + k, c)) = (u32x4){o4[0], o4[1], o4[2], o4[3]}; }
        }
#pragma unroll
        for (int e = 0; e < 4; ++e) { H[e] = an0[e] * H[e] + hn0[e]; H[4 + e] = an1[e] * H[4 + e] + hn1[e]; }
    }
}

__device__ __forceinline__ void mlstm_tok_unit(const KP& p, int j, int b, int n, LAS unsigned char* lds) {
    const int tid = otid(), lane = tid & 63, wave = tid >> 6;
    LAS float* RED = (LAS float*)lds;
    const bf16_t* Z = GP(const bf16_t, WS_HB);
    const int g = tid & 255, th = tid >> 8, c = 4 * g, row0 = b * SEQ + n * 64, t0 = th * 32, pos0 = n * 64 + t0;
    LAS float* EQ = (LAS float*)(lds + 8192); LAS float* EV = (LAS float*)(lds + 8192 + 32768);
    float cw[4][4], cb[4], wq[4][4], wk[4][4], wv[4][4];
#pragma unroll
    for (int k = 0; k < 4; ++k)
#pragma unroll
        for (int i = 0; i < 4; ++i) cw[k][i] = p.in[I_MCW][(size_t)(j * 4 + k) * 1024 + c + i];
#pragma unroll
    for (int i = 0; i < 4; ++i) cb[i] = p.in[I_MCB][j * 1024 + c + i];
#pragma unroll
    for (int i = 0; i < 4; ++i)
#pragma unroll
        for (int jj = 0; jj < 4; ++jj) { const size_t wi = ((size_t)(j * 256 + g) * 4 + i) * 4 + jj; wq[i][jj] = p.in[I_MWQ][wi]; wk[i][jj] = p.in[I_MWK][wi]; wv[i][jj] = p.in[I_MWV][wi]; }
    { const float* wif = p.in[I_MWIF] + (size_t)j * 3072 * 8;
#pragma unroll
      for (int i = 0; i < 4; ++i)
#pragma unroll
          for (int G = 0; G < 8; ++G) { float a = 0.f, v = 0.f;
#pragma unroll
              for (int jj = 0; jj < 4; ++jj) { a += wq[i][jj] * wif[(size_t)(c + jj) * 8 + G] + wk[i][jj] * wif[(size_t)(1024 + c + jj) * 8 + G]; v += wv[i][jj] * wif[(size_t)(2048 + c + jj) * 8 + G]; }
              EQ[(i * 8 + G) * 256 + g] = a; EV[(i * 8 + G) * 256 + g] = v; } }
    const bf16_t* zp = Z + (size_t)row0 * OD_N + c;
    float x3[4] = {0.f, 0.f, 0.f, 0.f}, x2[4] = {0.f, 0.f, 0.f, 0.f}, x1[4] = {0.f, 0.f, 0.f, 0.f};
    if (pos0 >= 3) { const u32x2 w = *(const u32x2*)(zp + (ptrdiff_t)(t0 - 3) * OD_N); x3[0] = bflo(w.x); x3[1] = bfhi(w.x); x3[2] = bflo(w.y); x3[3] = bfhi(w.y); }
    if (pos0 >= 2) { const u32x2 w = *(const u32x2*)(zp + (ptrdiff_t)(t0 - 2) * OD_N); x2[0] = bflo(w.x); x2[1] = bfhi(w.x); x2[2] = bflo(w.y); x2[3] = bfhi(w.y); }
    if (pos0 >= 1) { const u32x2 w = *(const u32x2*)(zp + (ptrdiff_t)(t0 - 1) * OD_N); x1[0] = bflo(w.x); x1[1] = bfhi(w.x); x1[2] = bflo(w.y); x1[3] = bfhi(w.y); }
    bf16_t* XC = GP(bf16_t, WS_XC) + (size_t)row0 * 1024 + c; bf16_t* Qb = GP(bf16_t, WS_Q) + (size_t)row0 * 1024 + c; bf16_t* Kb = GP(bf16_t, WS_KB) + (size_t)row0 * 1024 + c; bf16_t* Vb = GP(bf16_t, WS_V) + (size_t)row0 * 1024 + c;
    for (int i0 = 0; i0 < 32; i0 += 8) {
        u32x2 xw[8];
#pragma unroll
        for (int k8 = 0; k8 < 8; ++k8) xw[k8] = *(const u32x2*)(zp + (size_t)(t0 + i0 + k8) * OD_N);
#pragma unroll
        for (int k8 = 0; k8 < 8; ++k8) { const int t = t0 + i0 + k8; const u32x2 w = xw[k8];
        float xm[4] = {bflo(w.x), bfhi(w.x), bflo(w.y), bfhi(w.y)}; float xc[4], q[4], k[4], v[4];
#pragma unroll
        for (int ch = 0; ch < 4; ++ch) { const float a = cw[0][ch] * x3[ch] + cw[1][ch] * x2[ch] + cw[2][ch] * x1[ch] + cw[3][ch] * xm[ch] + cb[ch]; xc[ch] = pg8::silu_f(a); x3[ch] = x2[ch]; x2[ch] = x1[ch]; x1[ch] = xm[ch]; }
#pragma unroll
        for (int jj = 0; jj < 4; ++jj) { q[jj] = xc[0] * wq[0][jj] + xc[1] * wq[1][jj] + xc[2] * wq[2][jj] + xc[3] * wq[3][jj]; k[jj] = xc[0] * wk[0][jj] + xc[1] * wk[1][jj] + xc[2] * wk[2][jj] + xc[3] * wk[3][jj];
            v[jj] = xm[0] * wv[0][jj] + xm[1] * wv[1][jj] + xm[2] * wv[2][jj] + xm[3] * wv[3][jj]; }
        { u32x2 o; o.x = pk2(xc[0], xc[1]); o.y = pk2(xc[2], xc[3]); *(u32x2*)(XC + (size_t)t * 1024) = o; }
        { u32x2 o; o.x = pk2(q[0], q[1]); o.y = pk2(q[2], q[3]); *(u32x2*)(Qb + (size_t)t * 1024) = o; }
        { u32x2 o; o.x = pk2(k[0] * 0.0625f, k[1] * 0.0625f); o.y = pk2(k[2] * 0.0625f, k[3] * 0.0625f); *(u32x2*)(Kb + (size_t)t * 1024) = o; }
        { u32x2 o; o.x = pk2(v[0], v[1]); o.y = pk2(v[2], v[3]); *(u32x2*)(Vb + (size_t)t * 1024) = o; }
        float gp[8];
#pragma unroll
        for (int G = 0; G < 8; ++G) gp[G] = (xc[0] * EQ[(0 * 8 + G) * 256 + g] + xc[1] * EQ[(1 * 8 + G) * 256 + g]) + (xc[2] * EQ[(2 * 8 + G) * 256 + g] + xc[3] * EQ[(3 * 8 + G) * 256 + g]) + (xm[0] * EV[(0 * 8 + G) * 256 + g] + xm[1] * EV[(1 * 8 + G) * 256 + g]) + (xm[2] * EV[(2 * 8 + G) * 256 + g] + xm[3] * EV[(3 * 8 + G) * 256 + g]);
        float r4[4], r2[2], r1;
        { const bool hi = (lane & 32) != 0;
#pragma unroll
          for (int q4 = 0; q4 < 4; ++q4) { const float keep = hi ? gp[4 + q4] : gp[q4], send = hi ? gp[q4] : gp[4 + q4]; r4[q4] = keep + __shfl_xor(send, 32); } }
        { const bool hi = (lane & 16) != 0;
#pragma unroll
          for (int q2 = 0; q2 < 2; ++q2) { const float keep = hi ? r4[2 + q2] : r4[q2], send = hi ? r4[q2] : r4[2 + q2]; r2[q2] = keep + __shfl_xor(send, 16); } }
        { const bool hi = (lane & 8) != 0; const float keep = hi ? r2[1] : r2[0], send = hi ? r2[0] : r2[1]; r1 = keep + __shfl_xor(send, 8); }
        r1 += __shfl_xor(r1, 4); r1 += __shfl_xor(r1, 2); r1 += __shfl_xor(r1, 1);
        if ((lane & 7) == 0) RED[(t * 4 + (wave & 3)) * 8 + ((lane >> 3) & 7)] = r1;
        }
    }
    __syncthreads();
    { const int t = tid >> 3, G = tid & 7; const float s = p.in[I_MBIF][j * 8 + G] + (RED[(t * 4 + 0) * 8 + G] + RED[(t * 4 + 1) * 8 + G]) + (RED[(t * 4 + 2) * 8 + G] + RED[(t * 4 + 3) * 8 + G]);
      GP(float, WS_GATES)[(size_t)(row0 + t) * 8 + G] = s; }
    __syncthreads();
}

struct PoolPre { u32x4 rv[5]; };
__device__ __forceinline__ void pool_load(const KP& p, PoolPre& P, int b, int n, int g, int tid) {
    const bf16_t* Z = GP(const bf16_t, WS_HB); const int row0 = b * SEQ + n * 64;
#pragma unroll
    for (int k = 0; k < 5; ++k) { const int idx = tid + NTHREADS * k, rr = idx >> 5, sg = idx & 31; P.rv[k] = (u32x4){0u, 0u, 0u, 0u};
        if (idx < 79 * 32 && n * 64 + rr - 15 >= 0) P.rv[k] = *(const u32x4*)(Z + (size_t)(row0 + rr - 15) * OD_N + 2048 + g * 256 + sg * 8); }
}
__device__ __forceinline__ void pool_unit(const KP& p, int j, int b, int n, int g, LAS unsigned char* lds, PoolPre& pre) {
    const int tid = otid(), lane = tid & 63, wave = __builtin_amdgcn_readfirstlane(tid >> 6);
    LAS bf16_t* R = (LAS bf16_t*)lds;
    LAS bf16_t* A = (LAS bf16_t*)(lds + 41728);
    const int row0 = b * SEQ + n * 64;
    bf16x8 pf[2][8];
    { const bf16_t* PT = GP(const bf16_t, WS_POOLT) + (size_t)g * 65536;
#pragma unroll
      for (int jt = 0; jt < 2; ++jt)
#pragma unroll
          for (int ks = 0; ks < 8; ++ks) pf[jt][ks] = glb_frag(PT, 256, (2 * wave + jt) * 16, ks * 32, lane); }
#pragma unroll
    for (int k = 0; k < 5; ++k) { const int idx = tid + NTHREADS * k, rr = idx >> 5, sg = idx & 31; if (idx < 79 * 32) *(LAS u32x4*)(R + rr * 264 + sg * 8) = pre.rv[k]; }
    if (g < 3) pool_load(p, pre, b, n, g + 1, tid);
    __syncthreads();
    { const int c = tid & 255, th = tid >> 8, win = 2 << g, t0 = th * 32, pos0 = n * 64 + t0;
      float S = 0.f;
      for (int k = 1; k < win; ++k) S += bf2f(R[(15 + t0 - k) * 264 + c]);
#pragma unroll 8
      for (int i = 0; i < 32; ++i) { const int t = t0 + i, pos = pos0 + i; const float xv = bf2f(R[(15 + t) * 264 + c]); S += xv;
          const float cnt = (float)((pos + 1 < win) ? pos + 1 : win); A[t * 264 + c] = f2bf(S / cnt - xv);
          S -= bf2f(R[(15 + t - win + 1) * 264 + c]); } }
    __syncthreads();
    { f32x4 acc[2][4];
#pragma unroll
      for (int jt = 0; jt < 2; ++jt)
#pragma unroll
          for (int tt = 0; tt < 4; ++tt) acc[jt][tt] = F4ZERO;
#pragma unroll
      for (int ks = 0; ks < 8; ++ks) {
          bf16x8 bfr[4];
#pragma unroll
          for (int tt = 0; tt < 4; ++tt) bfr[tt] = lds_frag(A, 264, tt * 16, ks * 32, lane);
#pragma unroll
          for (int jt = 0; jt < 2; ++jt)
#pragma unroll
              for (int tt = 0; tt < 4; ++tt) acc[jt][tt] = MFMA16(pf[jt][ks], bfr[tt], acc[jt][tt]); }
      bf16_t* MIX = GP(bf16_t, WS_U);
#pragma unroll
      for (int jt = 0; jt < 2; ++jt) { const int jj = (2 * wave + jt) * 16 + (lane >> 4) * 4; const f32x4 sc = *(const f32x4*)(p.in[I_POOLS] + j * 1024 + g * 256 + jj);
#pragma unroll
          for (int tt = 0; tt < 4; ++tt) { const int t = tt * 16 + (lane & 15); const f32x4 o = acc[jt][tt] * sc; u32x2 w; w.x = pk2(o[0], o[1]); w.y = pk2(o[2], o[3]);
              *(u32x2*)(MIX + mix_off(row0 + t, 1024 + g * 256 + jj)) = w; } } }
    __syncthreads();
}

struct MuPre { u32x4 k[4], v[4]; float iv, gf; };
__device__ __forceinline__ void mlstm_u_load(const KP& p, MuPre& P, int b, int n, int h, int tid) {
    const int row0 = b * SEQ + n * 64, t = tid >> 3, sg = tid & 7;
    const u32x4* sk = (const u32x4*)(GP(const bf16_t, WS_KB) + (size_t)(row0 + t) * 1024 + h * 256 + sg * 32); const u32x4* sv = (const u32x4*)(GP(const bf16_t, WS_V) + (size_t)(row0 + t) * 1024 + h * 256 + sg * 32);
#pragma unroll
    for (int c = 0; c < 4; ++c) { P.k[c] = sk[c]; P.v[c] = sv[c]; }
    if (tid < 64) { const float* gt = GP(const float, WS_GATES) + (size_t)(row0 + tid) * 8; P.iv = gt[h]; P.gf = gt[4 + h]; }
}
__device__ __forceinline__ void mlstm_u_unit(const KP& p, int b, int n, int h, LAS unsigned char* lds, MuPre& pre, PoolPre& ppre) {
    const int tid = otid(), lane = tid & 63, wave = __builtin_amdgcn_readfirstlane(tid >> 6), g4 = lane >> 4;
    LAS bf16_t* Ks = (LAS bf16_t*)lds; LAS bf16_t* Vw = (LAS bf16_t*)(lds + 33792); LAS float* wl = (LAS float*)(lds + 67584);
    const int row0 = b * SEQ + n * 64, ug = (b * NCH + n) * 4 + h; (void)row0;
    if (wave == 0) { const int t = lane; const float iv = pre.iv, lf = logsigmoid_f(pre.gf);
        float bcum = lf;
#pragma unroll
        for (int o = 1; o < 64; o <<= 1) { const float v = __shfl_up(bcum, o); if (lane >= o) bcum += v; }
        const float bL = __shfl(bcum, 63), gg = bL - bcum + iv, mg = wave_max(gg);
        wl[t] = __expf(gg - mg);
        if (lane == 0) { GP(float, WS_SC)[ug * 2] = bL; GP(float, WS_SC)[ug * 2 + 1] = mg; } }
    const int t = tid >> 3, sg = tid & 7;
    u32x4 vv[4];
    { LAS u32x4* dk = (LAS u32x4*)(Ks + t * 264 + sg * 32); dk[0] = pre.k[0]; dk[1] = pre.k[1]; dk[2] = pre.k[2]; dk[3] = pre.k[3]; vv[0] = pre.v[0]; vv[1] = pre.v[1]; vv[2] = pre.v[2]; vv[3] = pre.v[3]; }
    if (h < 3) mlstm_u_load(p, pre, b, n, h + 1, tid); else pool_load(p, ppre, b, n, 0, tid);
    __syncthreads();
    { const float w = wl[t]; LAS u32x4* dv = (LAS u32x4*)(Vw + t * 264 + sg * 32);
#pragma unroll
      for (int c = 0; c < 4; ++c) { u32x4 o; o.x = pk2(bflo(vv[c].x) * w, bfhi(vv[c].x) * w); o.y = pk2(bflo(vv[c].y) * w, bfhi(vv[c].y) * w); o.z = pk2(bflo(vv[c].z) * w, bfhi(vv[c].z) * w); o.w = pk2(bflo(vv[c].w) * w, bfhi(vv[c].w) * w); dv[c] = o; } }
    __syncthreads();
    { bf16x8 a[2][2];
#pragma unroll
      for (int d2 = 0; d2 < 2; ++d2)
#pragma unroll
          for (int ks = 0; ks < 2; ++ks) a[d2][ks] = tr_frag(Ks, 264, 32 * ks + 8 * g4, 32 * ks + 8 * g4 + 4, 16 * (2 * wave + d2), lane);
      u32x2* um = (u32x2*)GP(bf16_t, WS_UM) + (size_t)ug * 16384 + lane;
#pragma unroll 4
      for (int jt = 0; jt < 16; ++jt) { const bf16x8 b0 = tr_frag(Vw, 264, 8 * g4, 8 * g4 + 4, 16 * jt, lane), b1 = tr_frag(Vw, 264, 32 + 8 * g4, 36 + 8 * g4, 16 * jt, lane);
#pragma unroll
          for (int d2 = 0; d2 < 2; ++d2) { f32x4 acc = MFMA16(a[d2][0], b0, F4ZERO); acc = MFMA16(a[d2][1], b1, acc); u32x2 w; w.x = pk2(acc[0], acc[1]); w.y = pk2(acc[2], acc[3]); um[((2 * wave + d2) * 16 + jt) * 64] = w; } } }
    if (tid < 256) { float s = 0.f;
#pragma unroll 8
        for (int s2 = 0; s2 < 64; ++s2) s += wl[s2] * bf2f(Ks[s2 * 264 + tid]);
        GP(float, WS_NU)[(size_t)ug * 256 + tid] = s; }
    __syncthreads();
}

__device__ __forceinline__ void ph_mlstm_state(const KP& p) {
    const int tid = otid(); const int G = gridDim.x, blk = obid();
    const u32x2* UM = (const u32x2*)GP(const bf16_t, WS_UM); u32x2* CS = (u32x2*)GP(bf16_t, WS_CS); const float* SC = GP(const float, WS_SC);
    const float* NU = GP(const float, WS_NU); float* NS = GP(float, WS_NS); float* MS = GP(float, WS_MS);
    int ci = tid < 4 ? blk * 4 + tid : (1 << 30);
    for (int gi = blk * NTHREADS + tid; gi < BATCH * 4 * 16384; gi += G * NTHREADS) {
        const int bh = gi >> 14, e = gi & 16383; const size_t ug0 = (size_t)((bh >> 2) * NCH * 4 + (bh & 3));
        const bool have = ci < BATCH * 4 * 64; const int bh2 = have ? ci >> 6 : 0, d4 = ci & 63; const size_t vg0 = (size_t)((bh2 >> 2) * NCH * 4 + (bh2 & 3));
        f32x4 C = F4ZERO, nv = F4ZERO; float m = 0.f, m2 = 0.f;
        for (int n0 = 0; n0 < NCH; n0 += 16) {
            u32x2 uw[16]; float2 sc2[16];
#pragma unroll
            for (int k = 0; k < 16; ++k) { const size_t ug = ug0 + (size_t)(n0 + k) * 4; uw[k] = __builtin_nontemporal_load(UM + ug * 16384 + e); sc2[k] = *(const float2*)(SC + ug * 2); }
            if (have) {
                f32x4 nu[16]; float2 sd2[16];
#pragma unroll
                for (int k = 0; k < 16; ++k) { const size_t vg = vg0 + (size_t)(n0 + k) * 4; nu[k] = *(const f32x4*)(NU + vg * 256 + 4 * d4); sd2[k] = *(const float2*)(SC + vg * 2); }
#pragma unroll
                for (int k = 0; k < 16; ++k) { const size_t vg = vg0 + (size_t)(n0 + k) * 4; const float bL = sd2[k].x, mg = sd2[k].y;
                    *(f32x4*)(NS + vg * 256 + 4 * d4) = nv; if (d4 == 0) MS[vg] = m2;
                    const float m_new = fmaxf(bL + m2, mg), decay = __expf(bL + m2 - m_new), sc = __expf(mg - m_new);
                    nv = nv * decay + nu[k] * sc; m2 = m_new; } }
#pragma unroll
            for (int k = 0; k < 16; ++k) { const size_t ug = ug0 + (size_t)(n0 + k) * 4; const float bL = sc2[k].x, mg = sc2[k].y;
                u32x2 w; w.x = pk2(C[0], C[1]); w.y = pk2(C[2], C[3]); __builtin_nontemporal_store(w, CS + ug * 16384 + e);
                const float m_new = fmaxf(bL + m, mg), decay = __expf(bL + m - m_new), sc = __expf(mg - m_new);
                C = C * decay + (f32x4){bflo(uw[k].x), bfhi(uw[k].x), bflo(uw[k].y), bfhi(uw[k].y)} * sc; m = m_new; }
        }
        if (have) ci += 4 * G;
    }
    for (; ci < BATCH * 4 * 64; ci += 4 * G) {
        const int bh2 = ci >> 6, d4 = ci & 63; const size_t vg0 = (size_t)((bh2 >> 2) * NCH * 4 + (bh2 & 3)); f32x4 nv = F4ZERO; float m2 = 0.f;
        for (int n = 0; n < NCH; ++n) { const size_t vg = vg0 + (size_t)n * 4; const f32x4 nu = *(const f32x4*)(NU + vg * 256 + 4 * d4); const float bL = SC[vg * 2], mg = SC[vg * 2 + 1];
            *(f32x4*)(NS + vg * 256 + 4 * d4) = nv; if (d4 == 0) MS[vg] = m2;
            const float m_new = fmaxf(bL + m2, mg), decay = __expf(bL + m2 - m_new), sc = __expf(mg - m_new); nv = nv * decay + nu * sc; m2 = m_new; }
    }
}

struct TilesML { u32x4 q[4], k[4], v[4]; };
__device__ __forceinline__ void mlstm_out_load(const KP& p, TilesML& T, int b, int n, int h, int tid) {
    const size_t ro = (size_t)(b * SEQ + n * 64 + (tid >> 3)) * 1024 + h * 256 + (tid & 7) * 32;
    const u32x4* sq = (const u32x4*)(GP(const bf16_t, WS_Q) + ro); const u32x4* sk = (const u32x4*)(GP(const bf16_t, WS_KB) + ro); const u32x4* sv = (const u32x4*)(GP(const bf16_t, WS_V) + ro);
#pragma unroll
    for (int c = 0; c < 4; ++c) { T.q[c] = sq[c]; T.k[c] = sk[c]; T.v[c] = sv[c]; }
}
__device__ __forceinline__ void mlstm_out_unit(const KP& p, int j, int b, int n, int h, LAS unsigned char* lds, TilesML& pre, bool has_next, int b2, int n2, int h2) {
    const int tid = otid(), lane = tid & 63, wave = __builtin_amdgcn_readfirstlane(tid >> 6), g4 = lane >> 4;
    LAS bf16_t* Qs = (LAS bf16_t*)lds; LAS bf16_t* Ks = (LAS bf16_t*)(lds + 33792); LAS bf16_t* Vs = (LAS bf16_t*)(lds + 67584);
    LAS float* bc = (LAS float*)(lds + 101376); LAS float* ig = bc + 64; LAS float* ml = bc + 128; LAS float* qnp = (LAS float*)(lds + 102144); LAS float* RSs = (LAS float*)(lds + 104192); LAS float* nvec = (LAS float*)(lds + 106240);
    LAS bf16_t* Ps = (LAS bf16_t*)(lds + 107264); LAS float* denp = (LAS float*)(lds + 116480); LAS float* OST = (LAS float*)lds;
    const int row0 = b * SEQ + n * 64, ug = (b * NCH + n) * 4 + h;
    const int t_ = tid >> 3, sg = tid & 7, c0 = h * 256 + sg * 32;
    u32x2 cf[2][16];
    { const u32x2* CS = (const u32x2*)GP(const bf16_t, WS_CS) + (size_t)ug * 16384 + lane;
#pragma unroll
      for (int j2 = 0; j2 < 2; ++j2)
#pragma unroll
          for (int dt = 0; dt < 16; ++dt) cf[j2][dt] = CS[(dt * 16 + 2 * wave + j2) * 64]; }
    if (wave == 0) { const int t = lane; const float* gt = GP(const float, WS_GATES) + (size_t)(row0 + t) * 8; const float iv = gt[h], lf = logsigmoid_f(gt[4 + h]);
        float bcum = lf;
#pragma unroll
        for (int o = 1; o < 64; o <<= 1) { const float v = __shfl_up(bcum, o); if (lane >= o) bcum += v; }
        float pm = iv - bcum;
#pragma unroll
        for (int o = 1; o < 64; o <<= 1) { const float v = __shfl_up(pm, o); if (lane >= o) pm = fmaxf(pm, v); }
        bc[t] = bcum; ig[t] = iv; ml[t] = bcum + pm; }
    { LAS u32x4* dq = (LAS u32x4*)(Qs + t_ * 264 + sg * 32); LAS u32x4* dk = (LAS u32x4*)(Ks + t_ * 264 + sg * 32); LAS u32x4* dv = (LAS u32x4*)(Vs + t_ * 264 + sg * 32);
#pragma unroll
      for (int c = 0; c < 4; ++c) { dq[c] = pre.q[c]; dk[c] = pre.k[c]; dv[c] = pre.v[c]; }
      if (tid < 256) nvec[tid] = GP(const float, WS_NS)[(size_t)ug * 256 + tid]; }
    const float m = GP(const float, WS_MS)[ug];
    __syncthreads();
    { const int t = tid & 63, part = tid >> 6; float s = 0.f;
#pragma unroll
      for (int dd = 0; dd < 32; dd += 2) { const unsigned w = *(const LAS unsigned*)(Qs + t * 264 + part * 32 + dd); s += bflo(w) * nvec[part * 32 + dd] + bfhi(w) * nvec[part * 32 + dd + 1]; }
      qnp[part * 64 + t] = s; }
    { const int tt = wave >> 1, stb = (wave & 1) * 2; f32x4 acc[2] = {F4ZERO, F4ZERO};
      if (stb <= tt) {
#pragma unroll
          for (int ks = 0; ks < 8; ++ks) { const bf16x8 a = lds_frag(Qs, 264, tt * 16, ks * 32, lane);
#pragma unroll
              for (int s2 = 0; s2 < 2; ++s2) acc[s2] = MFMA16(a, lds_frag(Ks, 264, (stb + s2) * 16, ks * 32, lane), acc[s2]); } }
#pragma unroll
      for (int s2 = 0; s2 < 2; ++s2) { const int s = (stb + s2) * 16 + (lane & 15); const float es = ig[s] - bc[s];
#pragma unroll
          for (int i = 0; i < 4; ++i) { const int t = tt * 16 + g4 * 4 + i; float pv = (s <= t) ? acc[s2][i] * __expf(bc[t] + es - ml[t]) : 0.f; Ps[t * 72 + s] = f2bf(pv);
              pv += __shfl_xor(pv, 1); pv += __shfl_xor(pv, 2); pv += __shfl_xor(pv, 4); pv += __shfl_xor(pv, 8);
              if ((lane & 15) == 0) denp[t * 4 + stb + s2] = pv; } } }
    u32x4 xr[4], zq[4];
    { const u32x4* sx = (const u32x4*)(GP(const bf16_t, WS_XC) + (size_t)(row0 + t_) * 1024 + c0); const u32x4* sz = (const u32x4*)(GP(const bf16_t, WS_HB) + (size_t)(row0 + t_) * OD_N + 1024 + c0);
#pragma unroll
      for (int c = 0; c < 4; ++c) { xr[c] = sx[c]; zq[c] = sz[c]; } }
    if (has_next) mlstm_out_load(p, pre, b2, n2, h2, tid);
    __syncthreads();
    f32x4 aN[2][4], aI[2][4];
#pragma unroll
    for (int j2 = 0; j2 < 2; ++j2)
#pragma unroll
        for (int tt = 0; tt < 4; ++tt) { aN[j2][tt] = F4ZERO; aI[j2][tt] = F4ZERO; }
#pragma unroll
    for (int k2 = 0; k2 < 2; ++k2) { bf16x8 bfr[4];
#pragma unroll
        for (int tt = 0; tt < 4; ++tt) bfr[tt] = lds_frag(Ps, 72, 16 * tt, 32 * k2, lane);
#pragma unroll
        for (int j2 = 0; j2 < 2; ++j2) { const bf16x8 a = tr_frag(Vs, 264, 32 * k2 + 8 * g4, 32 * k2 + 8 * g4 + 4, 16 * (2 * wave + j2), lane);
#pragma unroll
            for (int tt = 0; tt < 4; ++tt) aN[j2][tt] = MFMA16(a, bfr[tt], aN[j2][tt]); } }
#pragma unroll
    for (int ks = 0; ks < 8; ++ks) { bf16x8 bfr[4];
#pragma unroll
        for (int tt = 0; tt < 4; ++tt) bfr[tt] = lds_frag_perm(Qs, 264, 16 * tt, 32 * ks, lane);
#pragma unroll
        for (int j2 = 0; j2 < 2; ++j2) { const u32x4 w = {cf[j2][2 * ks].x, cf[j2][2 * ks].y, cf[j2][2 * ks + 1].x, cf[j2][2 * ks + 1].y}; const bf16x8 a = __builtin_bit_cast(bf16x8, w);
#pragma unroll
            for (int tt = 0; tt < 4; ++tt) aI[j2][tt] = MFMA16(a, bfr[tt], aI[j2][tt]); } }
#pragma unroll
    for (int tt = 0; tt < 4; ++tt) { const int t = 16 * tt + (lane & 15); float qn = 0.f;
#pragma unroll
        for (int pp = 0; pp < 8; ++pp) qn += qnp[pp * 64 + t];
        const float denl = (denp[t * 4] + denp[t * 4 + 1]) + (denp[t * 4 + 2] + denp[t * 4 + 3]);
        const float mt = fmaxf(bc[t] + m, ml[t]), el = __expf(ml[t] - mt), ei = __expf(bc[t] + m - mt), den = el * denl + ei * qn, inv = 1.0f / fmaxf(fabsf(den), __expf(-mt));
        float ss = 0.f;
#pragma unroll
        for (int j2 = 0; j2 < 2; ++j2) { const f32x4 o = (aN[j2][tt] * el + aI[j2][tt] * ei) * inv; aN[j2][tt] = o; ss += (o[0] * o[0] + o[1] * o[1]) + (o[2] * o[2] + o[3] * o[3]); }
        ss += __shfl_xor(ss, 16); ss += __shfl_xor(ss, 32);
        if (lane < 16) RSs[wave * 64 + 16 * tt + lane] = ss; }
    __syncthreads();
#pragma unroll
    for (int tt = 0; tt < 4; ++tt) { const int t = 16 * tt + (lane & 15); float tot = 0.f;
#pragma unroll
        for (int w2 = 0; w2 < 8; ++w2) tot += RSs[w2 * 64 + t];
        const float rs = rsqrtf(tot * (1.0f / 256.0f) + EPS);
#pragma unroll
        for (int j2 = 0; j2 < 2; ++j2) *(LAS f32x4*)(OST + t * 260 + 16 * (2 * wave + j2) + 4 * g4) = aN[j2][tt] * rs; }
    __syncthreads();
    { const f32x4* mn = (const f32x4*)(p.in[I_MNORM] + j * 1024 + c0); const f32x4* sk = (const f32x4*)(p.in[I_MSKIP] + j * 1024 + c0);
      u32x4* dst = (u32x4*)(GP(bf16_t, WS_U) + mix_off(row0 + t_, c0));
#pragma unroll
      for (int c = 0; c < 4; ++c) { const u32x4 xw = xr[c], zw = zq[c]; const f32x4 oa = *(const LAS f32x4*)(OST + t_ * 260 + sg * 32 + 8 * c), ob = *(const LAS f32x4*)(OST + t_ * 260 + sg * 32 + 8 * c + 4), ma = mn[2 * c], mb = mn[2 * c + 1], sa = sk[2 * c], sb = sk[2 * c + 1];
          u32x4 w; w.x = pk2(sigmoid_f(bflo(zw.x)) * (oa[0] * ma[0] + sa[0] * bflo(xw.x)), sigmoid_f(bfhi(zw.x)) * (oa[1] * ma[1] + sa[1] * bfhi(xw.x)));
          w.y = pk2(sigmoid_f(bflo(zw.y)) * (oa[2] * ma[2] + sa[2] * bflo(xw.y)), sigmoid_f(bfhi(zw.y)) * (oa[3] * ma[3] + sa[3] * bfhi(xw.y)));
          w.z = pk2(sigmoid_f(bflo(zw.z)) * (ob[0] * mb[0] + sb[0] * bflo(xw.z)), sigmoid_f(bfhi(zw.z)) * (ob[1] * mb[1] + sb[1] * bfhi(xw.z)));
          w.w = pk2(sigmoid_f(bflo(zw.w)) * (ob[2] * mb[2] + sb[2] * bflo(xw.w)), sigmoid_f(bfhi(zw.w)) * (ob[3] * mb[3] + sb[3] * bfhi(xw.w)));
          dst[c] = w; } }
    __syncthreads();
}

#ifndef PROBE
#define PROBE 0
#endif
enum Phase { PH_INIT = 0, PH_FFN1, PH_FFN2, PH_FNORM, PH_MIN, PH_E2, PH_E3, PH_E4, PH_O2, PH_O3, PH_O4, PH_O5, PH_MOUT, PH_MNORM };

template <int PH> __device__ __forceinline__ void run_phase(const KP& p, int l, int s, LAS unsigned char* lds, const bool DRY = false) {
    const int j = l >> 1, G = gridDim.x, blk = obid();
    const float* ng = p.in[I_NORMG] + (size_t)l * 6 * DM;
    if constexpr (PH == PH_INIT) {
        if (!(PROBE == 18 && DRY)) ph_norm0(p.in[I_X], GP(bf16_t, WS_XB), GP(float, WS_RS));
        if (!(PROBE == 19 && DRY)) ph_weights_part(p, 0, 0, lds);
    } else if constexpr (PH == PH_FFN1) {
        const int hf = s >> 1, ss = s & 1; constexpr int MH = M / FFN_SPLIT;
        pg8::Gemm g{GP(const bf16_t, WS_XB) + (size_t)hf * MH * DM, GP(const bf16_t, ss ? WS_W1B : WS_W1A), MH, 2 * DFF, DM}; pg8::StaticOrder S; S.init(MH, 2 * DFF, G, blk, WGM_FFN1);
        pg8::EpiSwiglu E{GP(bf16_t, WS_HB) + (size_t)hf * MH * DFF, DFF, GP(const float, WS_RS) + (size_t)hf * MH};
        pg8::gemm_phase<pg8::EpiSwiglu, pg8::StaticOrder, true, true, true, true>(lds, g, S, E);
    } else if constexpr (PH == PH_FFN2) {
        const int hf = s >> 1, ss = s & 1; constexpr int MH = M / FFN_SPLIT;
        pg8::Gemm g{GP(const bf16_t, WS_HB) + (size_t)hf * MH * DFF, GP(const bf16_t, ss ? WS_W2B : WS_W2A), MH, DM, DFF}; pg8::StaticOrder S; S.init(MH, DM, G, blk, WGM_FFN2);
        pg8::EpiBf16P E{GP(bf16_t, WS_HO) + (size_t)hf * MH * DM, DM, nullptr};
        pg8::gemm_phase<pg8::EpiBf16P, pg8::StaticOrder, true, true, true, true>(lds, g, S, E);
    } else if constexpr (PH == PH_FNORM) {
        const float* ga = ng + (s ? 5 : 1) * DM; const bool last = (s == 1 && l == DEPTH - 1);
        ph_norm(GP(const bf16_t, WS_XB), GP(const bf16_t, WS_HO), 0.5f, ga, (last || DRY) ? nullptr : GP(bf16_t, WS_XB), (last && !DRY) ? p.out : nullptr, GP(float, WS_RS));
        if (s == 1 && l + 1 < DEPTH) ph_weights_drain(p, l + 1, 0, lds);
    } else if constexpr (PH == PH_MIN) {
        const int N = (l & 1) ? OD_N : EV_NP;
        pg8::Gemm g{GP(const bf16_t, WS_XB), GP(const bf16_t, WS_WIN), M, N, DM}; pg8::StaticOrder S; S.init(M, N, G, blk, WGM_MIN);
        pg8::EpiBf16P E{GP(bf16_t, WS_HB), N, GP(const float, WS_RS)};
        pg8::gemm_phase<pg8::EpiBf16P, pg8::StaticOrder, true, true, true, true>(lds, g, S, E);
    } else if constexpr (PH == PH_E2) {
        if (!(PROBE == 22 && DRY) && blk < BATCH * NCH * 4) { GlaUC C; GlaUPre pre; int ch = blk & 3; gla_u_consts(p, C, j, ch, otid()); gla_u_load(p, pre, blk >> 9, (blk >> 2) & 127, ch, otid());
            for (int u = blk; u < BATCH * NCH * 4; u += G) { const int u2 = u + G; if ((u & 3) != ch) { ch = u & 3; gla_u_consts(p, C, j, ch, otid()); }
                gla_u_unit(p, C, u >> 9, (u >> 2) & 127, u & 3, lds, pre, u2 < BATCH * NCH * 4, u2 >> 9, (u2 >> 2) & 127, u2 & 3); } }
        if (!(PROBE == 21 && DRY) && blk < BATCH * NCH * 8) { LruC C; LruPre pre; int chd = blk & 7; lru_local_consts(p, C, j, chd, otid()); lru_local_load(p, pre, blk >> 10, (blk >> 3) & 127, chd, otid());
            for (int u = blk; u < BATCH * NCH * 8; u += G) { const int u2 = u + G; if ((u & 7) != chd) { chd = u & 7; lru_local_consts(p, C, j, chd, otid()); }
                lru_local_unit(p, C, u >> 10, (u >> 3) & 127, u & 7, lds, pre, u2 < BATCH * NCH * 8, u2 >> 10, (u2 >> 3) & 127, u2 & 7); } }
    } else if constexpr (PH == PH_E3) {
        if (!(PROBE == 26 && DRY)) ph_gla_state(p);
        if (!(PROBE == 25 && DRY)) for (int u = blk; u < BATCH * NCH / 2; u += G) lru_fix_unit(p, u >> 6, u & 63, lds);
    } else if constexpr (PH == PH_E4) {
        { TilesGLA pre; if (blk < BATCH * NCH * 4) gla_out_load(p, pre, blk >> 9, (blk >> 2) & 127, blk & 3, otid());
          for (int u = blk; u < BATCH * NCH * 4; u += G) { const int u2 = u + G; gla_out_unit(p, j, u >> 9, (u >> 2) & 127, u & 3, lds, pre, u2 < BATCH * NCH * 4, u2 >> 9, (u2 >> 2) & 127, u2 & 3); } }
        ph_weights_drain(p, l, 1, lds);
    } else if constexpr (PH == PH_O2) {
        for (int u = blk; u < BATCH * NCH; u += G) { const int b = u >> 7, n = u & 127;
            mlstm_tok_unit(p, j, b, n, lds);
            asm volatile("s_waitcnt vmcnt(0)" ::: "memory"); __syncthreads();
            MuPre pre; PoolPre ppre; mlstm_u_load(p, pre, b, n, 0, otid());
            for (int h = 0; h < 4; ++h) mlstm_u_unit(p, b, n, h, lds, pre, ppre);
            for (int g = 0; g < 4; ++g) pool_unit(p, j, b, n, g, lds, ppre); }
    } else if constexpr (PH == PH_O3) {
    } else if constexpr (PH == PH_O4) {
        ph_mlstm_state(p);
    } else if constexpr (PH == PH_O5) {
        { TilesML pre; if (blk < BATCH * NCH * 4) mlstm_out_load(p, pre, blk >> 9, (blk >> 2) & 127, blk & 3, otid());
          for (int u = blk; u < BATCH * NCH * 4; u += G) { const int u2 = u + G; mlstm_out_unit(p, j, u >> 9, (u >> 2) & 127, u & 3, lds, pre, u2 < BATCH * NCH * 4, u2 >> 9, (u2 >> 2) & 127, u2 & 3); } }
        ph_weights_drain(p, l, 1, lds);
    } else if constexpr (PH == PH_MOUT) {
        pg8::Gemm g{GP(const bf16_t, WS_U), GP(const bf16_t, WS_WOUT), M, DM, DM}; pg8::StaticOrder S; S.init(M, DM, G, blk, WGM_MOUT);
        pg8::EpiBf16P E{GP(bf16_t, WS_HO), DM, nullptr};
        pg8::gemm_phase<pg8::EpiBf16P, pg8::StaticOrder, true, true, true, true>(lds, g, S, E);
    } else if constexpr (PH == PH_MNORM) {
        ph_norm(GP(const bf16_t, WS_XB), GP(const bf16_t, WS_HO), 1.0f, ng + 3 * DM, DRY ? nullptr : GP(bf16_t, WS_XB), nullptr, GP(float, WS_RS));
    }
}


#define XB_TMO      128
#define XB_XCNT(j)  (256  + 64 * (j))
#define XB_XSUB(j)  (1280 + 64 * (j))
#define XB_XGEN(j)  (2304 + 64 * (j))
#define XB_TOP      3328
#define XB_TOPGEN   3392
#define XCD_BAR_WORDS 3456
#define XB_SPIN_CAP (1u << 18)

__device__ __forceinline__ unsigned xb_ld(unsigned* p)              { return __hip_atomic_load(p, __ATOMIC_RELAXED, __HIP_MEMORY_SCOPE_AGENT); }
__device__ __forceinline__ unsigned xb_add(unsigned* p, unsigned v) { return __hip_atomic_fetch_add(p, v, __ATOMIC_RELAXED, __HIP_MEMORY_SCOPE_AGENT); }
__device__ __forceinline__ unsigned xb_xcc_id() { return (unsigned)__builtin_amdgcn_s_getreg((3 << 11) | 20) & 0xFu; }
#define XB_SPIN(cond, bar) do { unsigned _sp = 0; while (cond) { __builtin_amdgcn_s_sleep(1); \
    if ((++_sp & 255u) == 0u) { if (xb_ld(&(bar)[XB_TMO])) break; if (_sp > XB_SPIN_CAP) { atomicAdd(&(bar)[XB_TMO], 1u); break; } } } } while (0)

struct XcdBarrier {
    unsigned* bar; unsigned x;
    volatile LAS unsigned* st;
};

__device__ __forceinline__ XcdBarrier xcd_barrier_post(unsigned* bar, volatile LAS unsigned* st) {
    XcdBarrier b; b.bar = bar; b.x = xb_xcc_id(); b.st = st;
    if (threadIdx.x == 0) (void)xb_add(&bar[XB_XCNT(b.x)], 1u);
    return b;
}
__device__ __forceinline__ void xcd_barrier_complete(unsigned* bar, unsigned x, unsigned& nloc, unsigned& nx) {
    const unsigned G = gridDim.x * gridDim.y * gridDim.z;
    unsigned sum, cnt, mine, sp = 0u;
    for (;;) {
        sum = 0u; cnt = 0u; mine = 0u;
#pragma unroll
        for (unsigned j = 0; j < 16; ++j) { const unsigned c = xb_ld(&bar[XB_XCNT(j)]); sum += c; cnt += (c > 0u) ? 1u : 0u; mine = (j == x) ? c : mine; }
        if (sum == G) break;
        __builtin_amdgcn_s_sleep(1);
        if ((++sp & 255u) == 0u) { if (xb_ld(&bar[XB_TMO])) break; if (sp > XB_SPIN_CAP) { atomicAdd(&bar[XB_TMO], 1u); break; } }
    }
    nloc = mine > 0u ? mine : 1u; nx = cnt > 0u ? cnt : 1u;
}

__device__ __forceinline__ void xcd_barrier(const XcdBarrier& b) {
    asm volatile("s_waitcnt vmcnt(0)" ::: "memory");
    __syncthreads();
    if (threadIdx.x == 0) {
        unsigned* bar = b.bar;
        __builtin_amdgcn_s_waitcnt(0);
        unsigned nloc = b.st[0], nx = b.st[1];
        if (nloc == 0u) { xcd_barrier_complete(bar, b.x, nloc, nx); b.st[0] = nloc; b.st[1] = nx; }
        const unsigned old = xb_add(&bar[XB_XSUB(b.x)], 1u);
        const unsigned gen = old / nloc;
        if (old + 1u == (gen + 1u) * nloc) {
            __builtin_amdgcn_fence(__ATOMIC_RELEASE, "agent");
            asm volatile("s_waitcnt vmcnt(0)" ::: "memory");
            const unsigned og = xb_add(&bar[XB_TOP], 1u);
            const unsigned tg = og / nx;
            if (og + 1u == (tg + 1u) * nx) xb_add(&bar[XB_TOPGEN], 1u);
            else XB_SPIN(xb_ld(&bar[XB_TOPGEN]) == tg, bar);
            __builtin_amdgcn_fence(__ATOMIC_ACQUIRE, "agent");
            xb_add(&bar[XB_XGEN(b.x)], 1u);
            asm volatile("s_waitcnt vmcnt(0)" ::: "memory");
        } else {
            XB_SPIN(xb_ld(&bar[XB_XGEN(b.x)]) == gen, bar);
            __builtin_amdgcn_fence(__ATOMIC_ACQUIRE, "agent");
            asm volatile("s_waitcnt vmcnt(0)" ::: "memory");
        }
    }
    __syncthreads();
}


__device__ __forceinline__ void xcd_barrier_fill(const XcdBarrier& b, const KP& p, int ql, int qpart, LAS unsigned char* lds) {
    asm volatile("s_waitcnt vmcnt(0)" ::: "memory");
    __syncthreads();
    if (threadIdx.x == 0) {
        unsigned* bar = b.bar;
        __builtin_amdgcn_s_waitcnt(0);
        unsigned nloc = b.st[0], nx = b.st[1];
        if (nloc == 0u) { xcd_barrier_complete(bar, b.x, nloc, nx); b.st[0] = nloc; b.st[1] = nx; }
        const unsigned old = xb_add(&bar[XB_XSUB(b.x)], 1u);
        const unsigned gen = old / nloc;
        if (old + 1u == (gen + 1u) * nloc) {
            __builtin_amdgcn_fence(__ATOMIC_RELEASE, "agent");
            asm volatile("s_waitcnt vmcnt(0)" ::: "memory");
            const unsigned og = xb_add(&bar[XB_TOP], 1u);
            const unsigned tg = og / nx;
            if (og + 1u == (tg + 1u) * nx) xb_add(&bar[XB_TOPGEN], 1u);
            else XB_SPIN(xb_ld(&bar[XB_TOPGEN]) == tg, bar);
            __builtin_amdgcn_fence(__ATOMIC_ACQUIRE, "agent");
            xb_add(&bar[XB_XGEN(b.x)], 1u);
            asm volatile("s_waitcnt vmcnt(0)" ::: "memory");
            b.st[2] = 0xFFFFFFFFu;
        } else b.st[2] = gen;
    }
    __syncthreads();
    const unsigned gen = b.st[2];
    if (gen != 0xFFFFFFFFu) {
        unsigned* xgen = &b.bar[XB_XGEN(b.x)];
        for (;;) {
            if ((unsigned)__builtin_amdgcn_readfirstlane((int)xb_ld(xgen)) != gen) break;
            if (!fill_step(p, ql, qpart, lds)) break;
        }
        if (threadIdx.x == 0) {
            XB_SPIN(xb_ld(xgen) == gen, b.bar);
            __builtin_amdgcn_fence(__ATOMIC_ACQUIRE, "agent");
            asm volatile("s_waitcnt vmcnt(0)" ::: "memory");
        }
    }
    __syncthreads();
}
constexpr int CW_BAR = 1024;
constexpr size_t CTL_ZERO_BYTES = 65536;
__global__ void __launch_bounds__(NTHREADS, 2) k_mega(KP p) {
    extern __shared__ __attribute__((aligned(16))) unsigned char smem[];
    LAS unsigned char* lds = (LAS unsigned char*)smem;
    volatile LAS unsigned* xbw = (volatile LAS unsigned*)(lds + LDS_BYTES - 16);
    if (threadIdx.x < 4) xbw[threadIdx.x] = 0u;
    __syncthreads();
    const XcdBarrier bar = xcd_barrier_post((unsigned*)(p.ws + WS_CTL) + CW_BAR, xbw);
#define PROBE_HIT(PH) ((PROBE == 1 && (PH == PH_FFN1 || PH == PH_FFN2 || PH == PH_MIN || PH == PH_MOUT)) || (PROBE == 2 && (PH == PH_INIT || PH == PH_FNORM || PH == PH_MNORM)) || \
    (PROBE == 3 && (PH == PH_E2 || PH == PH_E4 || PH == PH_O2 || PH == PH_O3 || PH == PH_O5)) || (PROBE == 4 && (PH == PH_E3 || PH == PH_O4)) || (PROBE == 5 && PH == PH_FFN1) || (PROBE == 6 && PH == PH_FFN2) || ((PROBE == 7 || PROBE == 21 || PROBE == 22) && PH == PH_E2) || (PROBE == 8 && PH == PH_E4) || (PROBE == 9 && PH == PH_O2) || ((PROBE == 10 || PROBE == 23 || PROBE == 24) && PH == PH_O3) || (PROBE == 11 && PH == PH_O5) || \
    (PROBE == 12 && PH == PH_MIN) || (PROBE == 13 && PH == PH_MOUT) || ((PROBE == 14 || PROBE == 18 || PROBE == 19) && PH == PH_INIT) || (PROBE == 15 && PH == PH_MNORM) || ((PROBE == 16 || PROBE == 25 || PROBE == 26) && PH == PH_E3) || (PROBE == 17 && PH == PH_O4))
#define xcd_barrier(b) do { XcdBarrier b_ = (b); asm volatile("" : "+s"(b_.x)); asm volatile("" : "+s"(b_.bar)); xcd_barrier(b_); if (PROBE == 20) xcd_barrier(b_); } while (0)
#define xcd_barrier_q(b, ql_, qp_) do { XcdBarrier b_ = (b); asm volatile("" : "+s"(b_.x)); asm volatile("" : "+s"(b_.bar)); xcd_barrier_fill(b_, p, ql_, qp_, lds); } while (0)
#define RUNP(PH, l_, s_) do { for (int rep_ = PROBE_HIT(PH) ? 0 : 1; rep_ < 2; ++rep_) { run_phase<PH>(p, l_, s_, lds, rep_ == 0); if (rep_ == 0) xcd_barrier(bar); } } while (0)
    RUNP(PH_INIT, 0, 0); xcd_barrier(bar);
    for (int l = 0; l < DEPTH; ++l) {
        for (int sub = 0; sub < 3; ++sub) {
            if (sub != 1) { const int s = sub >> 1;
                for (int hf = 0; hf < FFN_SPLIT; ++hf) {
                    RUNP(PH_FFN1, l, s + 2 * hf); xcd_barrier_q(bar, s == 0 ? l : l + 1, s == 0 ? 1 : 0);
                    RUNP(PH_FFN2, l, s + 2 * hf); xcd_barrier_q(bar, s == 0 ? l : l + 1, s == 0 ? 1 : 0);
                }
                RUNP(PH_FNORM, l, s); if (!(l == DEPTH - 1 && s == 1)) xcd_barrier(bar);
            } else {
                RUNP(PH_MIN, l, 0); xcd_barrier_q(bar, l, 1);
                if ((l & 1) == 0) {
                    RUNP(PH_E2, l, 0); xcd_barrier(bar);
                    RUNP(PH_E3, l, 0); xcd_barrier(bar);
                    RUNP(PH_E4, l, 0); xcd_barrier(bar);
                } else {
                    RUNP(PH_O2, l, 0); xcd_barrier(bar);
                    RUNP(PH_O4, l, 0); xcd_barrier(bar);
                    RUNP(PH_O5, l, 0); xcd_barrier(bar);
                }
                RUNP(PH_MOUT, l, 0); xcd_barrier_q(bar, l + 1, 0);
                RUNP(PH_MNORM, l, 0); xcd_barrier(bar);
            }
        }
    }
}

#ifndef MK_MULTI
#define MK_MULTI 0
#endif
template <int PH> __global__ void __launch_bounds__(NTHREADS, 2) k_phase(KP p, int l, int s) {
    extern __shared__ __attribute__((aligned(16))) unsigned char smem[];
    run_phase<PH>(p, l, s, (LAS unsigned char*)smem);
}

template <int PH> static void launch_phase(const KP& p, int l, int s, hipStream_t st) {
    static bool attr = false;
    if (!attr) { (void)hipFuncSetAttribute((const void*)k_phase<PH>, hipFuncAttributeMaxDynamicSharedMemorySize, LDS_BYTES); attr = true; }
    hipLaunchKernelGGL((k_phase<PH>), dim3(256), dim3(NTHREADS), LDS_BYTES, st, p, l, s);
}

extern "C" void kernel_launch(void* const* d_in, const int* in_sizes, int n_in, void* d_out, int out_size, void* d_ws, size_t ws_size, hipStream_t stream) {
    if (n_in != 30 || ws_size < WS_END) { fprintf(stderr, "kernel_launch: unexpected n_in %d or ws_size %zu (< %zu)\n", n_in, ws_size, (size_t)WS_END); return; }
    KP p{};
    for (int i = 0; i < 30; ++i) p.in[i] = (const float*)d_in[i];
    p.out = (float*)d_out; p.ws = (unsigned char*)d_ws;
#if MK_MULTI
    launch_phase<PH_INIT>(p, 0, 0, stream);
    for (int l = 0; l < DEPTH; ++l) {
        for (int hf = 0; hf < FFN_SPLIT; ++hf) { launch_phase<PH_FFN1>(p, l, 2 * hf, stream); launch_phase<PH_FFN2>(p, l, 2 * hf, stream); } launch_phase<PH_FNORM>(p, l, 0, stream);
        launch_phase<PH_MIN>(p, l, 0, stream);
        if ((l & 1) == 0) { launch_phase<PH_E2>(p, l, 0, stream); launch_phase<PH_E3>(p, l, 0, stream); launch_phase<PH_E4>(p, l, 0, stream); }
        else { launch_phase<PH_O2>(p, l, 0, stream); launch_phase<PH_O3>(p, l, 0, stream); launch_phase<PH_O4>(p, l, 0, stream); launch_phase<PH_O5>(p, l, 0, stream); }
        launch_phase<PH_MOUT>(p, l, 0, stream); launch_phase<PH_MNORM>(p, l, 0, stream);
        for (int hf = 0; hf < FFN_SPLIT; ++hf) { launch_phase<PH_FFN1>(p, l, 1 + 2 * hf, stream); launch_phase<PH_FFN2>(p, l, 1 + 2 * hf, stream); } launch_phase<PH_FNORM>(p, l, 1, stream);
    }
#else
    static int grid = 0;
    if (grid == 0) {
        int dev = 0, cus = 0, per_cu = 0;
        if (hipGetDevice(&dev) != hipSuccess || hipDeviceGetAttribute(&cus, hipDeviceAttributeMultiprocessorCount, dev) != hipSuccess) { fprintf(stderr, "kernel_launch: device query failed\n"); grid = -1; return; }
        if (hipFuncSetAttribute((const void*)k_mega, hipFuncAttributeMaxDynamicSharedMemorySize, LDS_BYTES) != hipSuccess) { fprintf(stderr, "kernel_launch: hipFuncSetAttribute failed\n"); grid = -1; return; }
        if (hipOccupancyMaxActiveBlocksPerMultiprocessor(&per_cu, (const void*)k_mega, NTHREADS, LDS_BYTES) != hipSuccess || per_cu < 1) { fprintf(stderr, "kernel_launch: occupancy query says %d blocks per CU\n", per_cu); per_cu = 1; }
        (void)hipGetLastError();
        grid = cus;
    }
    if (grid < 0) return;
    if (hipMemsetAsync((char*)d_ws + WS_CTL, 0, CTL_ZERO_BYTES, stream) != hipSuccess) { fprintf(stderr, "kernel_launch: memset failed\n"); return; }
    hipLaunchKernelGGL(k_mega, dim3(grid), dim3(NTHREADS), LDS_BYTES, stream, p);
#endif
}
```

Measured before the change: 19.35 ms.

## Pair GLA chunks to halve state scan, use hardware bf16 converts and fast rcp/sqrt

```diff
diff --git a/kernel.hip b/kernel.hip
--- a/kernel.hip
+++ b/kernel.hip
@@ -31,7 +31,9 @@
     __device__ __forceinline__ void done(const Unit&) const {}
 };
 
-__device__ __forceinline__ unsigned cvt_pk_bf16(float lo, float hi) { unsigned r; asm volatile("v_cvt_pk_bf16_f32 %0, %1, %2" : "=v"(r) : "v"(lo), "v"(hi)); return r; }
+typedef __bf16 hwbf2_t __attribute__((ext_vector_type(2)));
+typedef float hwf2_t __attribute__((ext_vector_type(2)));
+__device__ __forceinline__ unsigned cvt_pk_bf16(float lo, float hi) { const hwf2_t v = {lo, hi}; return __builtin_bit_cast(unsigned, __builtin_convertvector(v, hwbf2_t)); }
 typedef float f32x2 __attribute__((ext_vector_type(2)));
 __device__ __forceinline__ float silu_f(float x) { return x * __builtin_amdgcn_rcpf(1.0f + __expf(-x)); }
 struct EpiSwiglu {
@@ -271,8 +273,10 @@
 __device__ __forceinline__ float bf2f(bf16_t b) { return __uint_as_float(((unsigned)b) << 16); }
 __device__ __forceinline__ float bflo(unsigned w) { return __uint_as_float(w << 16); }
 __device__ __forceinline__ float bfhi(unsigned w) { return __uint_as_float(w & 0xffff0000u); }
-__device__ __forceinline__ bf16_t f2bf(float f) { unsigned u = __float_as_uint(f); u += 0x7fffu + ((u >> 16) & 1u); return (bf16_t)(u >> 16); }
-__device__ __forceinline__ unsigned pk2(float lo, float hi) { return (unsigned)f2bf(lo) | ((unsigned)f2bf(hi) << 16); }
+typedef __bf16 hwbf2 __attribute__((ext_vector_type(2)));
+typedef float hwf2 __attribute__((ext_vector_type(2)));
+__device__ __forceinline__ unsigned pk2(float lo, float hi) { const hwf2 v = {lo, hi}; return __builtin_bit_cast(unsigned, __builtin_convertvector(v, hwbf2)); }
+__device__ __forceinline__ bf16_t f2bf(float f) { return __builtin_bit_cast(bf16_t, (__bf16)f); }
 __device__ __forceinline__ float wave_sum(float v) {
 #pragma unroll
     for (int o = 1; o < 64; o <<= 1) v += __shfl_xor(v, o);
@@ -283,10 +287,13 @@
     for (int o = 1; o < 64; o <<= 1) v = fmaxf(v, __shfl_xor(v, o));
     return v;
 }
-__device__ __forceinline__ float sigmoid_f(float x) { return 1.0f / (1.0f + __expf(-x)); }
+__device__ __forceinline__ float sigmoid_f(float x) { return __builtin_amdgcn_rcpf(1.0f + __expf(-x)); }
 __device__ __forceinline__ float logsigmoid_f(float x) { return fminf(x, 0.0f) - __logf(1.0f + __expf(-fabsf(x))); }
 __device__ __forceinline__ float one_minus_exp_f(float x) { const float ser = -x * (1.0f + x * (0.5f + x * (0.16666667f + x * (0.041666668f + x * 0.008333334f)))); return x > -0.25f ? ser : 1.0f - __expf(x); }
-__device__ __forceinline__ float gelu_tanh_f(float x) { const float y = 0.7978845608028654f * (x + 0.044715f * x * x * x); const float t = 1.0f - 2.0f / (__expf(2.0f * y) + 1.0f); return 0.5f * x * (1.0f + t); }
+__device__ __forceinline__ float softplus_neg_f(float lam) { const float x = __expf(-lam), z = x / (2.0f + x), z2 = z * z;
+    const float ser = 2.0f * z * (1.0f + z2 * (0.33333334f + z2 * (0.2f + z2 * (0.14285715f + z2 * (0.11111111f + z2 * (0.09090909f + z2 * 0.07692308f))))));
+    return x > 1.0f ? __logf(1.0f + x) : ser; }
+__device__ __forceinline__ float gelu_tanh_f(float x) { const float y = 0.7978845608028654f * (x + 0.044715f * x * x * x); const float t = 1.0f - 2.0f * __builtin_amdgcn_rcpf(__expf(2.0f * y) + 1.0f); return 0.5f * x * (1.0f + t); }
 #define MFMA16(a, b, c) __builtin_amdgcn_mfma_f32_16x16x32_bf16((a), (b), (c), 0, 0, 0)
 __device__ __forceinline__ bf16x8 lds_frag(const LAS bf16_t* base, int ld, int r0, int k0, int lane) { return *(const LAS bf16x8*)(base + (r0 + (lane & 15)) * ld + k0 + (lane >> 4) * 8); }
 __device__ __forceinline__ bf16x8 glb_frag(const bf16_t* base, int ld, int r0, int k0, int lane) { return *(const bf16x8*)(base + (size_t)(r0 + (lane & 15)) * ld + k0 + (lane >> 4) * 8); }
@@ -441,6 +448,9 @@
     if (gw < M) { const u32x4* xr = (const u32x4*)(xin + XB_OFF(gw, lane)); const u32x4* hr = (const u32x4*)(h + (size_t)gw * DM) + lane;
 #pragma unroll
         for (int jx = 0; jx < 4; ++jx) { xn[jx] = xr[XB_JSTEP * jx]; hn[jx] = __builtin_nontemporal_load(hr + 64 * jx); } }
+    f32x4 gq[8];
+#pragma unroll
+    for (int jx = 0; jx < 4; ++jx) { gq[2 * jx] = ((const f32x4*)ga)[128 * jx + 2 * lane]; gq[2 * jx + 1] = ((const f32x4*)ga)[128 * jx + 2 * lane + 1]; }
     for (int row = gw; row < M; row += NGW) {
         u32x4 xw[4], hw[4];
 #pragma unroll
@@ -457,7 +467,7 @@
         ss = wave_sum(ss); const float rsh = rsqrtf(ss * (1.0f / DM) + EPS) * scale;
         float xv[32]; float s2 = 0.f;
 #pragma unroll
-        for (int jx = 0; jx < 4; ++jx) { const unsigned w4[4] = {xw[jx].x, xw[jx].y, xw[jx].z, xw[jx].w}; const f32x4 g0 = ((const f32x4*)ga)[128 * jx + 2 * lane], g1 = ((const f32x4*)ga)[128 * jx + 2 * lane + 1];
+        for (int jx = 0; jx < 4; ++jx) { const unsigned w4[4] = {xw[jx].x, xw[jx].y, xw[jx].z, xw[jx].w}; const f32x4 g0 = gq[2 * jx], g1 = gq[2 * jx + 1];
             const float g8[8] = {g0[0], g0[1], g0[2], g0[3], g1[0], g1[1], g1[2], g1[3]};
 #pragma unroll
             for (int e = 0; e < 4; ++e) { const float a = bflo(w4[e]) + hv[8 * jx + 2 * e] * g8[2 * e] * rsh, c = bfhi(w4[e]) + hv[8 * jx + 2 * e + 1] * g8[2 * e + 1] * rsh; xv[8 * jx + 2 * e] = a; xv[8 * jx + 2 * e + 1] = c; s2 += a * a + c * c; } }
@@ -479,7 +489,7 @@
 #pragma unroll
     for (int ks = 0; ks < 4; ++ks) { C.fa[ks] = glb_frag(waT, 128, wave * 16, ks * 32, lane); C.fx[ks] = glb_frag(wxT, 128, wave * 16, ks * 32, lane); }
     const float* cw = p.in[I_LCW] + (size_t)j * 4096; C.w0 = cw[ccq]; C.w1 = cw[1024 + ccq]; C.w2 = cw[2048 + ccq]; C.w3 = cw[3072 + ccq]; C.cb = p.in[I_LCB][j * 1024 + ccq];
-    C.ba = p.in[I_LBA][j * 1024 + cj]; C.bx = p.in[I_LBX][j * 1024 + cj]; C.sp = log1pf(__expf(-p.in[I_LLAM][j * 1024 + cj]));
+    C.ba = p.in[I_LBA][j * 1024 + cj]; C.bx = p.in[I_LBX][j * 1024 + cj]; C.sp = softplus_neg_f(p.in[I_LLAM][j * 1024 + cj]);
 #pragma unroll
     for (int ks = 0; ks < 4; ++ks) { asm volatile("" : "+v"(C.fa[ks])); asm volatile("" : "+v"(C.fx[ks])); }
     asm volatile("" : "+v"(C.w0), "+v"(C.w1), "+v"(C.w2), "+v"(C.w3), "+v"(C.cb), "+v"(C.ba), "+v"(C.bx), "+v"(C.sp));
@@ -520,7 +530,7 @@
       for (int tt = 0; tt < 4; ++tt)
 #pragma unroll
           for (int i = 0; i < 4; ++i) { const int t = tt * 16 + (lane >> 4) * 4 + i; const float r = sigmoid_f(aa[tt][i] + ba), ig = sigmoid_f(ax[tt][i] + bx);
-              const float la = -8.0f * r * sp, xcv = bf2f(A[t * 136 + jj]); LA[t * 132 + jj] = la; BI[t * 132 + jj] = sqrtf(one_minus_exp_f(2.0f * la)) * ig * xcv; } }
+              const float la = -8.0f * r * sp, xcv = bf2f(A[t * 136 + jj]); LA[t * 132 + jj] = la; BI[t * 132 + jj] = __builtin_amdgcn_sqrtf(one_minus_exp_f(2.0f * la)) * ig * xcv; } }
     __syncthreads();
     { const int t0 = q * 16; float cs = 0.f, h = 0.f; float hs[16], cc_[16];
 #pragma unroll
@@ -556,9 +566,9 @@
     P.k[0] = sk[0]; P.k[1] = sk[1]; P.v[0] = sv[0]; P.v[1] = sv[1]; P.v[2] = sv[2]; P.v[3] = sv[3];
     if (tid < 128) { const int t2 = tid >> 1, half = tid & 1; P.g = *(const u32x4*)(Z + (size_t)(row0 + t2) * EV_NP + 5120 + half * 8); }
 }
-__device__ __forceinline__ void gla_u_unit(const KP& p, const GlaUC& C, int b, int n, int h, LAS unsigned char* lds, GlaUPre& pre, bool has_next, int b2, int n2, int h2) {
+__device__ __forceinline__ void gla_u_unit(const KP& p, const GlaUC& C, int b, int n, int h, LAS unsigned char* lds, GlaUPre& pre, bool has_next, int b2, int n2, int h2, f32x4 (&ua)[16], const bool first) {
     const int tid = otid(), lane = tid & 63, wave = __builtin_amdgcn_readfirstlane(tid >> 6), g4 = lane >> 4;
-    LAS bf16_t* Kr = (LAS bf16_t*)lds; LAS bf16_t* Vs = (LAS bf16_t*)(lds + 17408); LAS float* SEG = (LAS float*)(lds + 51200); LAS float* GLR = (LAS float*)(lds + 53248);
+    LAS bf16_t* Kr = (LAS bf16_t*)lds; LAS bf16_t* Vs = (LAS bf16_t*)(lds + 17408); LAS float* SEG = (LAS float*)(lds + 51200); LAS float* GLR = (LAS float*)(lds + 53248); LAS float* DEs = (LAS float*)(lds + 57344);
     const int ug = (b * NCH + n) * 4 + h;
     { const int t = tid >> 3, sg = tid & 7;
       LAS u32x4* dk = (LAS u32x4*)(Kr + t * 136 + sg * 16); dk[0] = pre.k[0]; dk[1] = pre.k[1];
@@ -583,36 +593,47 @@
       float* bcg = GP(float, WS_BC) + (size_t)ug * 8192;
 #pragma unroll
       for (int i = 0; i < 16; ++i) { const int t = q * 16 + i; const float bc = pref + lc[i]; const float kv = bf2f(Kr[t * 136 + d]); Kr[t * 136 + d] = f2bf(kv * __expf(blast - bc)); bcg[t * 128 + d] = bc; }
-      if (q == 0) GP(float, WS_DEC)[(size_t)ug * 128 + d] = __expf(blast); }
+      if (q == 0) { const float de = __expf(blast); GP(float, WS_DEC)[(size_t)ug * 128 + d] = de; DEs[d] = de; } }
     __syncthreads();
     { bf16x8 a[2];
 #pragma unroll
       for (int ks = 0; ks < 2; ++ks) a[ks] = tr_frag(Kr, 136, 32 * ks + 8 * g4, 32 * ks + 8 * g4 + 4, 16 * wave, lane);
       u32x2* ug_ = (u32x2*)GP(bf16_t, WS_UG) + (size_t)ug * 8192 + (size_t)(wave * 16) * 64 + lane;
-#pragma unroll 4
+      const f32x4 dq = *(const LAS f32x4*)(DEs + 16 * wave + 4 * g4);
+#pragma unroll
       for (int jt = 0; jt < 16; ++jt) { const bf16x8 b0 = tr_frag(Vs, 264, 8 * g4, 8 * g4 + 4, 16 * jt, lane), b1 = tr_frag(Vs, 264, 32 + 8 * g4, 36 + 8 * g4, 16 * jt, lane);
-          f32x4 acc = MFMA16(a[0], b0, F4ZERO); acc = MFMA16(a[1], b1, acc); u32x2 w; w.x = pk2(acc[0], acc[1]); w.y = pk2(acc[2], acc[3]); ug_[jt * 64] = w; } }
-    __syncthreads();
-}
-
-__device__ __forceinline__ void ph_gla_state(const KP& p) {
-    const int tid = otid(); const int G = gridDim.x;
+          f32x4 acc = first ? F4ZERO : ua[jt] * dq; acc = MFMA16(a[0], b0, acc); acc = MFMA16(a[1], b1, acc); ua[jt] = acc;
+          if (!first) { u32x2 w; w.x = pk2(acc[0], acc[1]); w.y = pk2(acc[2], acc[3]); ug_[jt * 64] = w; } } }
+    __syncthreads();
+}
+
+__device__ __forceinline__ void ph_gla_state(const KP& p, LAS unsigned char* lds) {
+    const int tid = otid(); const int G = gridDim.x; LAS float* DP = (LAS float*)lds;
     const u32x2* UG = (const u32x2*)GP(const bf16_t, WS_UG); const float* DEC = GP(const float, WS_DEC); u32x2* SS = (u32x2*)GP(bf16_t, WS_SS);
-    for (int gi = obid() * NTHREADS + tid; gi < BATCH * 4 * 8192; gi += G * NTHREADS) {
-        const int bh = gi >> 13, e = gi & 8191, b = bh >> 2, h = bh & 3, d0 = 16 * (e >> 10) + 4 * ((e & 63) >> 4);
+    for (int g0 = obid() * NTHREADS; g0 < BATCH * 4 * 8192; g0 += G * NTHREADS) {
+        const int gi = g0 + tid, bh = g0 >> 13, e = gi & 8191, b = bh >> 2, h = bh & 3, dt = (g0 & 8191) >> 10, g4 = (tid & 63) >> 4;
         const size_t ug0 = (size_t)(b * NCH * 4 + h);
+        auto load = [&](u32x2 (&U)[8], int pr0) {
+#pragma unroll
+            for (int k = 0; k < 8; ++k) U[k] = __builtin_nontemporal_load(UG + (ug0 + (size_t)(2 * (pr0 + k) + 1) * 4) * 8192 + e); };
+        u32x2 Ua[8], Ub[8];
+        load(Ua, 0);
+        for (int i = tid; i < 1024; i += NTHREADS) { const int pr = i >> 4, dd = i & 15; const size_t ug = ug0 + (size_t)(2 * pr) * 4; DP[i] = DEC[ug * 128 + 16 * dt + dd] * DEC[(ug + 4) * 128 + 16 * dt + dd]; }
+        __syncthreads();
         f32x4 S = F4ZERO;
-        for (int n0 = 0; n0 < NCH; n0 += 8) {
-            u32x2 U[8]; f32x4 dv[8];
-#pragma unroll
-            for (int k = 0; k < 8; ++k) { const size_t ug = ug0 + (size_t)(n0 + k) * 4; U[k] = __builtin_nontemporal_load(UG + ug * 8192 + e); dv[k] = *(const f32x4*)(DEC + ug * 128 + d0); }
-#pragma unroll
-            for (int k = 0; k < 8; ++k) { const size_t ug = ug0 + (size_t)(n0 + k) * 4; u32x2 w; w.x = pk2(S[0], S[1]); w.y = pk2(S[2], S[3]); __builtin_nontemporal_store(w, SS + ug * 8192 + e); S = S * dv[k] + (f32x4){bflo(U[k].x), bfhi(U[k].x), bflo(U[k].y), bfhi(U[k].y)}; }
-        }
-    }
-}
-
-struct TilesGLA { u32x4 q[2], k[2], v[4]; f32x4 c[4]; };
+        auto step = [&](const u32x2 (&U)[8], int pr0) {
+#pragma unroll
+            for (int k = 0; k < 8; ++k) { const int pr = pr0 + k; const size_t ug = ug0 + (size_t)(2 * pr) * 4; u32x2 w; w.x = pk2(S[0], S[1]); w.y = pk2(S[2], S[3]); __builtin_nontemporal_store(w, SS + ug * 8192 + e);
+                S = S * *(const LAS f32x4*)(DP + pr * 16 + 4 * g4) + (f32x4){bflo(U[k].x), bfhi(U[k].x), bflo(U[k].y), bfhi(U[k].y)}; } };
+        for (int pr0 = 0; pr0 < NCH / 2; pr0 += 16) {
+            load(Ub, pr0 + 8); step(Ua, pr0);
+            if (pr0 + 16 < NCH / 2) load(Ua, pr0 + 16);
+            step(Ub, pr0 + 8); }
+        __syncthreads();
+    }
+}
+
+struct TilesGLA { u32x4 q[2], k[2], v[4]; f32x4 c[4]; float dec; };
 __device__ __forceinline__ void gla_out_load(const KP& p, TilesGLA& T, int b, int n, int h, int tid) {
     const int t_ = tid >> 3, sg = tid & 7, row0 = b * SEQ + n * 64, ug = (b * NCH + n) * 4 + h; const bf16_t* zr = GP(const bf16_t, WS_HB) + (size_t)(row0 + t_) * EV_NP;
     const u32x4* sq = (const u32x4*)(zr + 2048 + h * 128 + sg * 16); const u32x4* sk = (const u32x4*)(zr + 2560 + h * 128 + sg * 16); const u32x4* sv = (const u32x4*)(zr + 3072 + h * 256 + sg * 32);
@@ -620,21 +641,21 @@
     T.q[0] = sq[0]; T.q[1] = sq[1]; T.k[0] = sk[0]; T.k[1] = sk[1];
 #pragma unroll
     for (int c = 0; c < 4; ++c) { T.v[c] = sv[c]; T.c[c] = sb[c]; }
-}
-__device__ __forceinline__ void gla_out_unit(const KP& p, int j, int b, int n, int h, LAS unsigned char* lds, TilesGLA& pre, bool has_next, int b2, int n2, int h2) {
+    if (tid < 128) T.dec = GP(const float, WS_DEC)[(size_t)ug * 128 + tid];
+}
+__device__ __forceinline__ void gla_out_unit(const KP& p, int j, int b, int n, int h, LAS unsigned char* lds, TilesGLA& pre, bool has_next, int b2, int n2, int h2, u32x2 (&sf)[2][8], const bool first) {
     const int tid = otid(), lane = tid & 63, wave = __builtin_amdgcn_readfirstlane(tid >> 6), g4 = lane >> 4;
-    LAS bf16_t* Qd = (LAS bf16_t*)lds; LAS bf16_t* Ki = (LAS bf16_t*)(lds + 17408); LAS bf16_t* Vs = (LAS bf16_t*)(lds + 34816); LAS bf16_t* Ps = (LAS bf16_t*)(lds + 68608); LAS float* RSs = (LAS float*)(lds + 77824); LAS float* OST = (LAS float*)lds;
+    LAS bf16_t* Qd = (LAS bf16_t*)lds; LAS bf16_t* Ki = (LAS bf16_t*)(lds + 17408); LAS bf16_t* Vs = (LAS bf16_t*)(lds + 34816); LAS bf16_t* Ps = (LAS bf16_t*)(lds + 68608); LAS float* RSs = (LAS float*)(lds + 77824); LAS float* DEs = (LAS float*)(lds + 79872); LAS float* OST = (LAS float*)lds;
     const bf16_t* Z = GP(const bf16_t, WS_HB);
     const int row0 = b * SEQ + n * 64, ug = (b * NCH + n) * 4 + h;
     const int t_ = tid >> 3, sg = tid & 7; const bf16_t* zr = Z + (size_t)(row0 + t_) * EV_NP;
-    u32x4 rr[4]; u32x2 sf[2][8];
+    u32x4 rr[4];
     { const u32x4 q0 = pre.q[0], q1 = pre.q[1], k0 = pre.k[0], k1 = pre.k[1], v0 = pre.v[0], v1 = pre.v[1], v2 = pre.v[2], v3 = pre.v[3]; const f32x4 c0 = pre.c[0], c1 = pre.c[1], c2 = pre.c[2], c3 = pre.c[3];
-      { const u32x2* SS = (const u32x2*)GP(const bf16_t, WS_SS) + (size_t)ug * 8192 + lane;
+      if (first) { const u32x2* SS = (const u32x2*)GP(const bf16_t, WS_SS) + (size_t)ug * 8192 + lane;
 #pragma unroll
         for (int j2 = 0; j2 < 2; ++j2)
 #pragma unroll
             for (int dt = 0; dt < 8; ++dt) sf[j2][dt] = SS[(dt * 16 + 2 * wave + j2) * 64]; }
-      { const u32x4* sr = (const u32x4*)(zr + 4096 + h * 256 + sg * 32); rr[0] = sr[0]; rr[1] = sr[1]; rr[2] = sr[2]; rr[3] = sr[3]; }
       LAS u32x4* dv = (LAS u32x4*)(Vs + t_ * 264 + sg * 32); dv[0] = v0; dv[1] = v1; dv[2] = v2; dv[3] = v3;
       const unsigned qw[8] = {q0.x, q0.y, q0.z, q0.w, q1.x, q1.y, q1.z, q1.w}, kw[8] = {k0.x, k0.y, k0.z, k0.w, k1.x, k1.y, k1.z, k1.w};
       const float bc[16] = {c0[0], c0[1], c0[2], c0[3], c1[0], c1[1], c1[2], c1[3], c2[0], c2[1], c2[2], c2[3], c3[0], c3[1], c3[2], c3[3]};
@@ -644,6 +665,7 @@
           qo[e] = pk2(bflo(qw[e]) * 0.08838834764831845f * e0, bfhi(qw[e]) * 0.08838834764831845f * e1); ko[e] = pk2(bflo(kw[e]) * __builtin_amdgcn_rcpf(e0), bfhi(kw[e]) * __builtin_amdgcn_rcpf(e1)); }
       LAS u32x4* dq = (LAS u32x4*)(Qd + t_ * 136 + sg * 16); dq[0] = (u32x4){qo[0], qo[1], qo[2], qo[3]}; dq[1] = (u32x4){qo[4], qo[5], qo[6], qo[7]};
       LAS u32x4* dk = (LAS u32x4*)(Ki + t_ * 136 + sg * 16); dk[0] = (u32x4){ko[0], ko[1], ko[2], ko[3]}; dk[1] = (u32x4){ko[4], ko[5], ko[6], ko[7]}; }
+    if (tid < 128) DEs[tid] = pre.dec;
     if (has_next) gla_out_load(p, pre, b2, n2, h2, tid);
     __syncthreads();
     { const int tt = wave >> 1, stb = (wave & 1) * 2; f32x4 acc[2] = {F4ZERO, F4ZERO};
@@ -678,12 +700,28 @@
         for (int j2 = 0; j2 < 2; ++j2) { const u32x4 w = {sf[j2][2 * ks].x, sf[j2][2 * ks].y, sf[j2][2 * ks + 1].x, sf[j2][2 * ks + 1].y}; const bf16x8 a = __builtin_bit_cast(bf16x8, w);
 #pragma unroll
             for (int tt = 0; tt < 4; ++tt) o[j2][tt] = MFMA16(a, bfr[tt], o[j2][tt]); } }
+    if (first) {
+        const LAS float* decp = DEs + 4 * g4;
+#pragma unroll
+        for (int j2 = 0; j2 < 2; ++j2) { const bf16x8 bv0 = tr_frag(Vs, 264, 8 * g4, 8 * g4 + 4, 16 * (2 * wave + j2), lane), bv1 = tr_frag(Vs, 264, 32 + 8 * g4, 36 + 8 * g4, 16 * (2 * wave + j2), lane);
+#pragma unroll
+            for (int dq = 0; dq < 8; dq += 2) { f32x4 sa[2];
+#pragma unroll
+                for (int d2 = 0; d2 < 2; ++d2) { const int dt = dq + d2; sa[d2] = (f32x4){bflo(sf[j2][dt].x), bfhi(sf[j2][dt].x), bflo(sf[j2][dt].y), bfhi(sf[j2][dt].y)};
+                    sa[d2] = MFMA16(tr_frag(Ki, 136, 8 * g4, 8 * g4 + 4, 16 * dt, lane), bv0, sa[d2]); sa[d2] = MFMA16(tr_frag(Ki, 136, 32 + 8 * g4, 36 + 8 * g4, 16 * dt, lane), bv1, sa[d2]); }
+#pragma unroll
+                for (int d2 = 0; d2 < 2; ++d2) { const int dt = dq + d2; const f32x4 dc = *(const LAS f32x4*)(decp + 16 * dt); const f32x4 r = sa[d2] * dc; sf[j2][dt].x = pk2(r[0], r[1]); sf[j2][dt].y = pk2(r[2], r[3]); } } } }
 #pragma unroll
     for (int tt = 0; tt < 4; ++tt) { float ss = 0.f;
 #pragma unroll
         for (int j2 = 0; j2 < 2; ++j2) ss += (o[j2][tt][0] * o[j2][tt][0] + o[j2][tt][1] * o[j2][tt][1]) + (o[j2][tt][2] * o[j2][tt][2] + o[j2][tt][3] * o[j2][tt][3]);
         ss += __shfl_xor(ss, 16); ss += __shfl_xor(ss, 32);
         if (lane < 16) RSs[wave * 64 + 16 * tt + lane] = ss; }
+    { const u32x4* sr = (const u32x4*)(zr + 4096 + h * 256 + sg * 32); rr[0] = sr[0]; rr[1] = sr[1]; rr[2] = sr[2]; rr[3] = sr[3]; }
+    f32x4 gnv[8];
+    { const f32x4* gn = (const f32x4*)(p.in[I_GNORM] + j * 1024 + h * 256 + sg * 32);
+#pragma unroll
+      for (int c = 0; c < 8; ++c) gnv[c] = gn[c]; }
     __syncthreads();
 #pragma unroll
     for (int tt = 0; tt < 4; ++tt) { const int t = 16 * tt + (lane & 15); float tot = 0.f;
@@ -693,10 +731,9 @@
 #pragma unroll
         for (int j2 = 0; j2 < 2; ++j2) *(LAS f32x4*)(OST + t * 260 + 16 * (2 * wave + j2) + 4 * g4) = o[j2][tt] * rs; }
     __syncthreads();
-    { const f32x4* gn = (const f32x4*)(p.in[I_GNORM] + j * 1024 + h * 256 + sg * 32);
-      u32x4* dst = (u32x4*)(GP(bf16_t, WS_U) + mix_off(row0 + t_, 1024 + h * 256 + sg * 32));
-#pragma unroll
-      for (int c = 0; c < 4; ++c) { const u32x4 rw = rr[c]; const f32x4 oa = *(const LAS f32x4*)(OST + t_ * 260 + sg * 32 + 8 * c), ob = *(const LAS f32x4*)(OST + t_ * 260 + sg * 32 + 8 * c + 4), ga = gn[2 * c], gb = gn[2 * c + 1];
+    { u32x4* dst = (u32x4*)(GP(bf16_t, WS_U) + mix_off(row0 + t_, 1024 + h * 256 + sg * 32));
+#pragma unroll
+      for (int c = 0; c < 4; ++c) { const u32x4 rw = rr[c]; const f32x4 oa = *(const LAS f32x4*)(OST + t_ * 260 + sg * 32 + 8 * c), ob = *(const LAS f32x4*)(OST + t_ * 260 + sg * 32 + 8 * c + 4), ga = gnv[2 * c], gb = gnv[2 * c + 1];
           u32x4 w; w.x = pk2(oa[0] * ga[0] * pg8::silu_f(bflo(rw.x)), oa[1] * ga[1] * pg8::silu_f(bfhi(rw.x))); w.y = pk2(oa[2] * ga[2] * pg8::silu_f(bflo(rw.y)), oa[3] * ga[3] * pg8::silu_f(bfhi(rw.y)));
           w.z = pk2(ob[0] * gb[0] * pg8::silu_f(bflo(rw.z)), ob[1] * gb[1] * pg8::silu_f(bfhi(rw.z))); w.w = pk2(ob[2] * gb[2] * pg8::silu_f(bflo(rw.w)), ob[3] * gb[3] * pg8::silu_f(bfhi(rw.w)));
           dst[c] = w; } }
@@ -757,7 +794,7 @@
     LAS float* RED = (LAS float*)lds;
     const bf16_t* Z = GP(const bf16_t, WS_HB);
     const int g = tid & 255, th = tid >> 8, c = 4 * g, row0 = b * SEQ + n * 64, t0 = th * 32, pos0 = n * 64 + t0;
-    LAS float* EQ = (LAS float*)(lds + 8192); LAS float* EV = (LAS float*)(lds + 8192 + 32768);
+    LAS float* TB = (LAS float*)(lds + 8192) + g * 68;
     float cw[4][4], cb[4], wq[4][4], wk[4][4], wv[4][4];
 #pragma unroll
     for (int k = 0; k < 4; ++k)
@@ -776,7 +813,7 @@
           for (int G = 0; G < 8; ++G) { float a = 0.f, v = 0.f;
 #pragma unroll
               for (int jj = 0; jj < 4; ++jj) { a += wq[i][jj] * wif[(size_t)(c + jj) * 8 + G] + wk[i][jj] * wif[(size_t)(1024 + c + jj) * 8 + G]; v += wv[i][jj] * wif[(size_t)(2048 + c + jj) * 8 + G]; }
-              EQ[(i * 8 + G) * 256 + g] = a; EV[(i * 8 + G) * 256 + g] = v; } }
+              TB[i * 8 + G] = a; TB[32 + i * 8 + G] = v; } }
     const bf16_t* zp = Z + (size_t)row0 * OD_N + c;
     float x3[4] = {0.f, 0.f, 0.f, 0.f}, x2[4] = {0.f, 0.f, 0.f, 0.f}, x1[4] = {0.f, 0.f, 0.f, 0.f};
     if (pos0 >= 3) { const u32x2 w = *(const u32x2*)(zp + (ptrdiff_t)(t0 - 3) * OD_N); x3[0] = bflo(w.x); x3[1] = bfhi(w.x); x3[2] = bflo(w.y); x3[3] = bfhi(w.y); }
@@ -801,7 +838,11 @@
         { u32x2 o; o.x = pk2(v[0], v[1]); o.y = pk2(v[2], v[3]); *(u32x2*)(Vb + (size_t)t * 1024) = o; }
         float gp[8];
 #pragma unroll
-        for (int G = 0; G < 8; ++G) gp[G] = (xc[0] * EQ[(0 * 8 + G) * 256 + g] + xc[1] * EQ[(1 * 8 + G) * 256 + g]) + (xc[2] * EQ[(2 * 8 + G) * 256 + g] + xc[3] * EQ[(3 * 8 + G) * 256 + g]) + (xm[0] * EV[(0 * 8 + G) * 256 + g] + xm[1] * EV[(1 * 8 + G) * 256 + g]) + (xm[2] * EV[(2 * 8 + G) * 256 + g] + xm[3] * EV[(3 * 8 + G) * 256 + g]);
+        for (int G = 0; G < 8; ++G) gp[G] = 0.f;
+#pragma unroll
+        for (int i = 0; i < 4; ++i) { const f32x4 q0 = *(const LAS f32x4*)(TB + i * 8), q1 = *(const LAS f32x4*)(TB + i * 8 + 4), v0 = *(const LAS f32x4*)(TB + 32 + i * 8), v1 = *(const LAS f32x4*)(TB + 32 + i * 8 + 4);
+#pragma unroll
+            for (int G = 0; G < 4; ++G) { gp[G] += xc[i] * q0[G] + xm[i] * v0[G]; gp[4 + G] += xc[i] * q1[G] + xm[i] * v1[G]; } }
         float r4[4], r2[2], r1;
         { const bool hi = (lane & 32) != 0;
 #pragma unroll
@@ -847,7 +888,7 @@
       for (int k = 1; k < win; ++k) S += bf2f(R[(15 + t0 - k) * 264 + c]);
 #pragma unroll 8
       for (int i = 0; i < 32; ++i) { const int t = t0 + i, pos = pos0 + i; const float xv = bf2f(R[(15 + t) * 264 + c]); S += xv;
-          const float cnt = (float)((pos + 1 < win) ? pos + 1 : win); A[t * 264 + c] = f2bf(S / cnt - xv);
+          const float cnt = (float)((pos + 1 < win) ? pos + 1 : win); A[t * 264 + c] = f2bf(S * __builtin_amdgcn_rcpf(cnt) - xv);
           S -= bf2f(R[(15 + t - win + 1) * 264 + c]); } }
     __syncthreads();
     { f32x4 acc[2][4];
@@ -956,12 +997,16 @@
     }
 }
 
-struct TilesML { u32x4 q[4], k[4], v[4]; };
+struct TilesML { u32x4 q[4], k[4], v[4]; float iv, gf, nv, m; };
 __device__ __forceinline__ void mlstm_out_load(const KP& p, TilesML& T, int b, int n, int h, int tid) {
     const size_t ro = (size_t)(b * SEQ + n * 64 + (tid >> 3)) * 1024 + h * 256 + (tid & 7) * 32;
     const u32x4* sq = (const u32x4*)(GP(const bf16_t, WS_Q) + ro); const u32x4* sk = (const u32x4*)(GP(const bf16_t, WS_KB) + ro); const u32x4* sv = (const u32x4*)(GP(const bf16_t, WS_V) + ro);
 #pragma unroll
     for (int c = 0; c < 4; ++c) { T.q[c] = sq[c]; T.k[c] = sk[c]; T.v[c] = sv[c]; }
+    const int ug = (b * NCH + n) * 4 + h;
+    if (tid < 64) { const float* gt = GP(const float, WS_GATES) + (size_t)(b * SEQ + n * 64 + tid) * 8; T.iv = gt[h]; T.gf = gt[4 + h]; }
+    if (tid < 256) T.nv = GP(const float, WS_NS)[(size_t)ug * 256 + tid];
+    T.m = GP(const float, WS_MS)[ug];
 }
 __device__ __forceinline__ void mlstm_out_unit(const KP& p, int j, int b, int n, int h, LAS unsigned char* lds, TilesML& pre, bool has_next, int b2, int n2, int h2) {
     const int tid = otid(), lane = tid & 63, wave = __builtin_amdgcn_readfirstlane(tid >> 6), g4 = lane >> 4;
@@ -976,7 +1021,7 @@
       for (int j2 = 0; j2 < 2; ++j2)
 #pragma unroll
           for (int dt = 0; dt < 16; ++dt) cf[j2][dt] = CS[(dt * 16 + 2 * wave + j2) * 64]; }
-    if (wave == 0) { const int t = lane; const float* gt = GP(const float, WS_GATES) + (size_t)(row0 + t) * 8; const float iv = gt[h], lf = logsigmoid_f(gt[4 + h]);
+    if (wave == 0) { const int t = lane; const float iv = pre.iv, lf = logsigmoid_f(pre.gf);
         float bcum = lf;
 #pragma unroll
         for (int o = 1; o < 64; o <<= 1) { const float v = __shfl_up(bcum, o); if (lane >= o) bcum += v; }
@@ -987,8 +1032,8 @@
     { LAS u32x4* dq = (LAS u32x4*)(Qs + t_ * 264 + sg * 32); LAS u32x4* dk = (LAS u32x4*)(Ks + t_ * 264 + sg * 32); LAS u32x4* dv = (LAS u32x4*)(Vs + t_ * 264 + sg * 32);
 #pragma unroll
       for (int c = 0; c < 4; ++c) { dq[c] = pre.q[c]; dk[c] = pre.k[c]; dv[c] = pre.v[c]; }
-      if (tid < 256) nvec[tid] = GP(const float, WS_NS)[(size_t)ug * 256 + tid]; }
-    const float m = GP(const float, WS_MS)[ug];
+      if (tid < 256) nvec[tid] = pre.nv; }
+    const float m = pre.m;
     __syncthreads();
     { const int t = tid & 63, part = tid >> 6; float s = 0.f;
 #pragma unroll
@@ -1038,12 +1083,16 @@
 #pragma unroll
         for (int pp = 0; pp < 8; ++pp) qn += qnp[pp * 64 + t];
         const float denl = (denp[t * 4] + denp[t * 4 + 1]) + (denp[t * 4 + 2] + denp[t * 4 + 3]);
-        const float mt = fmaxf(bc[t] + m, ml[t]), el = __expf(ml[t] - mt), ei = __expf(bc[t] + m - mt), den = el * denl + ei * qn, inv = 1.0f / fmaxf(fabsf(den), __expf(-mt));
+        const float mt = fmaxf(bc[t] + m, ml[t]), el = __expf(ml[t] - mt), ei = __expf(bc[t] + m - mt), den = el * denl + ei * qn, inv = __builtin_amdgcn_rcpf(fmaxf(fabsf(den), __expf(-mt)));
         float ss = 0.f;
 #pragma unroll
         for (int j2 = 0; j2 < 2; ++j2) { const f32x4 o = (aN[j2][tt] * el + aI[j2][tt] * ei) * inv; aN[j2][tt] = o; ss += (o[0] * o[0] + o[1] * o[1]) + (o[2] * o[2] + o[3] * o[3]); }
         ss += __shfl_xor(ss, 16); ss += __shfl_xor(ss, 32);
         if (lane < 16) RSs[wave * 64 + 16 * tt + lane] = ss; }
+    f32x4 mnv[8], skv[8];
+    { const f32x4* mn = (const f32x4*)(p.in[I_MNORM] + j * 1024 + c0); const f32x4* sk = (const f32x4*)(p.in[I_MSKIP] + j * 1024 + c0);
+#pragma unroll
+      for (int c = 0; c < 8; ++c) { mnv[c] = mn[c]; skv[c] = sk[c]; } }
     __syncthreads();
 #pragma unroll
     for (int tt = 0; tt < 4; ++tt) { const int t = 16 * tt + (lane & 15); float tot = 0.f;
@@ -1053,10 +1102,9 @@
 #pragma unroll
         for (int j2 = 0; j2 < 2; ++j2) *(LAS f32x4*)(OST + t * 260 + 16 * (2 * wave + j2) + 4 * g4) = aN[j2][tt] * rs; }
     __syncthreads();
-    { const f32x4* mn = (const f32x4*)(p.in[I_MNORM] + j * 1024 + c0); const f32x4* sk = (const f32x4*)(p.in[I_MSKIP] + j * 1024 + c0);
-      u32x4* dst = (u32x4*)(GP(bf16_t, WS_U) + mix_off(row0 + t_, c0));
-#pragma unroll
-      for (int c = 0; c < 4; ++c) { const u32x4 xw = xr[c], zw = zq[c]; const f32x4 oa = *(const LAS f32x4*)(OST + t_ * 260 + sg * 32 + 8 * c), ob = *(const LAS f32x4*)(OST + t_ * 260 + sg * 32 + 8 * c + 4), ma = mn[2 * c], mb = mn[2 * c + 1], sa = sk[2 * c], sb = sk[2 * c + 1];
+    { u32x4* dst = (u32x4*)(GP(bf16_t, WS_U) + mix_off(row0 + t_, c0));
+#pragma unroll
+      for (int c = 0; c < 4; ++c) { const u32x4 xw = xr[c], zw = zq[c]; const f32x4 oa = *(const LAS f32x4*)(OST + t_ * 260 + sg * 32 + 8 * c), ob = *(const LAS f32x4*)(OST + t_ * 260 + sg * 32 + 8 * c + 4), ma = mnv[2 * c], mb = mnv[2 * c + 1], sa = skv[2 * c], sb = skv[2 * c + 1];
           u32x4 w; w.x = pk2(sigmoid_f(bflo(zw.x)) * (oa[0] * ma[0] + sa[0] * bflo(xw.x)), sigmoid_f(bfhi(zw.x)) * (oa[1] * ma[1] + sa[1] * bfhi(xw.x)));
           w.y = pk2(sigmoid_f(bflo(zw.y)) * (oa[2] * ma[2] + sa[2] * bflo(xw.y)), sigmoid_f(bfhi(zw.y)) * (oa[3] * ma[3] + sa[3] * bfhi(xw.y)));
           w.z = pk2(sigmoid_f(bflo(zw.z)) * (ob[0] * mb[0] + sb[0] * bflo(xw.z)), sigmoid_f(bfhi(zw.z)) * (ob[1] * mb[1] + sb[1] * bfhi(xw.z)));
@@ -1096,18 +1144,23 @@
         pg8::EpiBf16P E{GP(bf16_t, WS_HB), N, GP(const float, WS_RS)};
         pg8::gemm_phase<pg8::EpiBf16P, pg8::StaticOrder, true, true, true, true>(lds, g, S, E);
     } else if constexpr (PH == PH_E2) {
-        if (!(PROBE == 22 && DRY) && blk < BATCH * NCH * 4) { GlaUC C; GlaUPre pre; int ch = blk & 3; gla_u_consts(p, C, j, ch, otid()); gla_u_load(p, pre, blk >> 9, (blk >> 2) & 127, ch, otid());
-            for (int u = blk; u < BATCH * NCH * 4; u += G) { const int u2 = u + G; if ((u & 3) != ch) { ch = u & 3; gla_u_consts(p, C, j, ch, otid()); }
-                gla_u_unit(p, C, u >> 9, (u >> 2) & 127, u & 3, lds, pre, u2 < BATCH * NCH * 4, u2 >> 9, (u2 >> 2) & 127, u2 & 3); } }
+        { constexpr int NP = BATCH * (NCH / 2) * 4;
+          if (!(PROBE == 22 && DRY) && blk < NP) { GlaUC C; GlaUPre pre; f32x4 ua[16]; int ch = blk & 3; gla_u_consts(p, C, j, ch, otid()); gla_u_load(p, pre, blk >> 8, 2 * ((blk >> 2) & 63), ch, otid());
+            for (int u = blk; u < NP; u += G) { const int u2 = u + G, b = u >> 8, n = 2 * ((u >> 2) & 63), h = u & 3; if (h != ch) { ch = h; gla_u_consts(p, C, j, ch, otid()); }
+                for (int half = 0; half < 2; ++half) { const bool fst = half == 0;
+                    gla_u_unit(p, C, b, n + half, h, lds, pre, fst || u2 < NP, fst ? b : u2 >> 8, fst ? n + 1 : 2 * ((u2 >> 2) & 63), fst ? h : u2 & 3, ua, fst); } } } }
         if (!(PROBE == 21 && DRY) && blk < BATCH * NCH * 8) { LruC C; LruPre pre; int chd = blk & 7; lru_local_consts(p, C, j, chd, otid()); lru_local_load(p, pre, blk >> 10, (blk >> 3) & 127, chd, otid());
             for (int u = blk; u < BATCH * NCH * 8; u += G) { const int u2 = u + G; if ((u & 7) != chd) { chd = u & 7; lru_local_consts(p, C, j, chd, otid()); }
                 lru_local_unit(p, C, u >> 10, (u >> 3) & 127, u & 7, lds, pre, u2 < BATCH * NCH * 8, u2 >> 10, (u2 >> 3) & 127, u2 & 7); } }
     } else if constexpr (PH == PH_E3) {
-        if (!(PROBE == 26 && DRY)) ph_gla_state(p);
+        if (!(PROBE == 26 && DRY)) ph_gla_state(p, lds);
         if (!(PROBE == 25 && DRY)) for (int u = blk; u < BATCH * NCH / 2; u += G) lru_fix_unit(p, u >> 6, u & 63, lds);
     } else if constexpr (PH == PH_E4) {
-        { TilesGLA pre; if (blk < BATCH * NCH * 4) gla_out_load(p, pre, blk >> 9, (blk >> 2) & 127, blk & 3, otid());
-          for (int u = blk; u < BATCH * NCH * 4; u += G) { const int u2 = u + G; gla_out_unit(p, j, u >> 9, (u >> 2) & 127, u & 3, lds, pre, u2 < BATCH * NCH * 4, u2 >> 9, (u2 >> 2) & 127, u2 & 3); } }
+        { TilesGLA pre; u32x2 sf[2][8]; constexpr int NP = BATCH * (NCH / 2) * 4;
+          if (blk < NP) gla_out_load(p, pre, blk >> 8, 2 * ((blk >> 2) & 63), blk & 3, otid());
+          for (int u = blk; u < NP; u += G) { const int u2 = u + G, b = u >> 8, n = 2 * ((u >> 2) & 63), h = u & 3;
+              for (int half = 0; half < 2; ++half) { const bool fst = half == 0;
+                  gla_out_unit(p, j, b, n + half, h, lds, pre, fst || u2 < NP, fst ? b : u2 >> 8, fst ? n + 1 : 2 * ((u2 >> 2) & 63), fst ? h : u2 & 3, sf, fst); } } }
         ph_weights_drain(p, l, 1, lds);
     } else if constexpr (PH == PH_O2) {
         for (int u = blk; u < BATCH * NCH; u += G) { const int b = u >> 7, n = u & 127;
```

Result: no change. 19.01 ms (-1.8%).
